# Optimization experiments

Measured on AMD Instinct MI355X. Metric: run time of the kernel, lower is better.

The kernel has to match this reference:

```python
"""Hybrid decoder layer with Hymba-style parallel head groups: an RWKV-7 time-mixing group and a native-sparse-attention (NSA) group share one pre-RMSNorm, one combined input projection and one output projection. A dense SwiGLU FFN follows, with a final RMSNorm.

Inputs:  x (BATCH, SEQ, D_MODEL) float32, positions (BATCH, SEQ) int32 (absolute positions used for rotary), and per-layer weights stacked on a leading DEPTH axis.
Output:  (BATCH, SEQ, D_MODEL).
"""
import jax, jax.numpy as jnp
from jax import lax

D_MODEL = 1024
BATCH = 2
SEQ = 16384
DEPTH = 1

R_HEADS = 8
R_HEAD_DIM = 64
R_WIDTH = R_HEADS * R_HEAD_DIM
DECAY_LORA = 64
ICLR_LORA = 64
GATE_LORA = 160
LNX_EPS = 64e-5
R_COLS = 3 * R_WIDTH + DECAY_LORA + ICLR_LORA + GATE_LORA
N_Q_HEADS = 8
N_KV_HEADS = 2
GQA = N_Q_HEADS // N_KV_HEADS
HEAD_DIM = 64
N_WIDTH = N_Q_HEADS * HEAD_DIM
KV_WIDTH = N_KV_HEADS * HEAD_DIM
N_COLS = N_WIDTH + 6 * KV_WIDTH + 3 * N_Q_HEADS
CMP_BLOCK = 32
CMP_STRIDE = 16
CMP_HIDDEN = 256
SEL_BLOCK = 64
SEL_TOPK = 16
WINDOW = 512
Q_BLOCK = 128
ROPE_THETA = 500000.0
ROT_DIM = HEAD_DIM // 4
IN_COLS = R_COLS + N_COLS
MIX_WIDTH = R_WIDTH + N_WIDTH
D_FF = ((8 * D_MODEL + 3 * 256 - 1) // (3 * 256)) * 256
NORM_EPS = 1e-6
MASK = -1e30
FORCE = 1e6


def rms_norm(x, g):
    xf = x.astype(jnp.float32)
    y = xf * lax.rsqrt(jnp.mean(xf * xf, axis=-1, keepdims=True) + NORM_EPS)
    return (y * g.astype(jnp.float32)).astype(x.dtype)


def partial_rope(x, pos):
    half = ROT_DIM // 2
    inv_freq = jnp.power(jnp.float32(ROPE_THETA), -jnp.arange(half, dtype=jnp.float32) * 2.0 / ROT_DIM)
    ang = pos.astype(jnp.float32)[..., None] * inv_freq
    cos = jnp.cos(ang)[:, :, None, :]
    sin = jnp.sin(ang)[:, :, None, :]
    xf = x.astype(jnp.float32)
    x1 = xf[..., :half]
    x2 = xf[..., half:ROT_DIM]
    out = jnp.concatenate([x1 * cos - x2 * sin, x2 * cos + x1 * sin, xf[..., ROT_DIM:]], axis=-1)
    return out.astype(x.dtype)


def rwkv7_group(cols, mu_shift, w0, w2, a0, a2, g2, k_k, k_a, r_k, lnx_w, lnx_b):
    """RWKV-7 time mixing on its slice of the combined projection. cols: (B, S, R_COLS)."""
    B, S, _ = cols.shape
    f32 = jnp.float32
    prev = jnp.pad(cols, ((0, 0), (1, 0), (0, 0)))[:, :-1]
    cols = cols + (prev - cols) * mu_shift
    o = 0
    r = cols[..., o:o + R_WIDTH]; o += R_WIDTH
    k = cols[..., o:o + R_WIDTH]; o += R_WIDTH
    v = cols[..., o:o + R_WIDTH]; o += R_WIDTH
    w_lat = cols[..., o:o + DECAY_LORA]; o += DECAY_LORA
    a_lat = cols[..., o:o + ICLR_LORA]; o += ICLR_LORA
    g_lat = cols[..., o:o + GATE_LORA]

    w = -jax.nn.softplus(-(w0 + jnp.tanh(w_lat) @ w2).astype(f32)) - 0.5
    decay = jnp.exp(-jnp.exp(w))
    a = jax.nn.sigmoid((a0 + a_lat @ a2).astype(f32))
    g = jax.nn.sigmoid(g_lat) @ g2
    kk = (k * k_k).astype(f32)
    k_mod = k.astype(f32) * (1.0 + (a - 1.0) * k_a.astype(f32))

    heads = lambda t: t.astype(f32).reshape(B, S, R_HEADS, R_HEAD_DIM)
    kk = heads(kk)
    kk = kk / jnp.maximum(jnp.sqrt(jnp.sum(kk * kk, axis=-1, keepdims=True)), 1e-12)
    rh, kh, vh, ah, wh = heads(r), heads(k_mod), heads(v), heads(a), heads(decay)

    def step(state, inp):
        r_t, w_t, k_t, v_t, an_t, b_t = inp
        sa = jnp.einsum('bhvk,bhk->bhv', state, an_t)
        state = state * w_t[:, :, None, :] + sa[..., None] * b_t[:, :, None, :] + v_t[..., None] * k_t[:, :, None, :]
        return state, jnp.einsum('bhvk,bhk->bhv', state, r_t)

    seq_first = lambda t: jnp.moveaxis(t, 1, 0)
    state0 = jnp.zeros((B, R_HEADS, R_HEAD_DIM, R_HEAD_DIM), f32)
    xs = (seq_first(rh), seq_first(wh), seq_first(kh), seq_first(vh), seq_first(-kk), seq_first(kk * ah))
    _, y = lax.scan(step, state0, xs)
    y = jnp.moveaxis(y, 0, 1)

    mean = jnp.mean(y, axis=-1, keepdims=True)
    var = jnp.mean(jnp.square(y - mean), axis=-1, keepdims=True)
    y = ((y - mean) * lax.rsqrt(var + LNX_EPS)).reshape(B, S, R_WIDTH) * lnx_w + lnx_b
    bonus = jnp.sum(rh * kh * r_k.astype(f32), axis=-1, keepdims=True) * vh
    y = (y + bonus.reshape(B, S, R_WIDTH)) * g
    return y.astype(cols.dtype)


def compress(t, pe, w1, b1, w2):
    """NSA compression: blocks of CMP_BLOCK tokens with stride CMP_STRIDE -> one token via an MLP
    with intra-block position embedding. t: (B, Hk, S, D) -> (B, Hk, n_cmp, D)."""
    B, Hk, S, D = t.shape
    n_blk = S // CMP_STRIDE
    n_sub = CMP_BLOCK // CMP_STRIDE
    n_cmp = n_blk - n_sub + 1
    blocks = t.reshape(B, Hk, n_blk, CMP_STRIDE, D)
    win = jnp.concatenate([blocks[:, :, i:i + n_cmp] for i in range(n_sub)], axis=3)
    win = (win + pe).reshape(B, Hk, n_cmp, CMP_BLOCK * D)
    return jax.nn.silu(win @ w1 + b1) @ w2


def nsa_group(cols, positions, pe_k, wk1, bk1, wk2, pe_v, wv1, bv1, wv2):
    """Native sparse attention on its slice of the combined projection. cols: (B, S, N_COLS)."""
    B, S, _ = cols.shape
    f32 = jnp.float32
    scale = HEAD_DIM ** -0.5
    q = partial_rope(cols[..., :N_WIDTH].reshape(B, S, N_Q_HEADS, HEAD_DIM), positions)
    q = q.reshape(B, S, N_KV_HEADS, GQA, HEAD_DIM).transpose(0, 2, 3, 1, 4)

    def kv(i, rope):
        o = N_WIDTH + i * KV_WIDTH
        t = cols[..., o:o + KV_WIDTH].reshape(B, S, N_KV_HEADS, HEAD_DIM)
        if rope:
            t = partial_rope(t, positions)
        return t.transpose(0, 2, 1, 3)

    k_cmp, v_cmp = kv(0, False), kv(1, False)
    k_slc, v_slc = kv(2, True), kv(3, True)
    k_win, v_win = kv(4, True), kv(5, True)
    gates = jax.nn.sigmoid(cols[..., N_WIDTH + 6 * KV_WIDTH:].reshape(B, S, N_KV_HEADS, GQA, 3))
    gates = gates.transpose(0, 2, 3, 1, 4)

    kc = compress(k_cmp, pe_k, wk1, bk1, wk2)
    vc = compress(v_cmp, pe_v, wv1, bv1, wv2)
    n_cmp = kc.shape[2]
    pos_c = positions[:, CMP_BLOCK - 1::CMP_STRIDE][:, :n_cmp]
    kc = partial_rope(kc.transpose(0, 2, 1, 3), pos_c).transpose(0, 2, 1, 3)
    cmp_end = jnp.arange(n_cmp) * CMP_STRIDE + CMP_BLOCK - 1

    n_sel = S // SEL_BLOCK
    n_top = min(SEL_TOPK, n_sel)
    ks_blocks = k_slc.reshape(B, N_KV_HEADS, n_sel, SEL_BLOCK, HEAD_DIM)
    vs_blocks = v_slc.reshape(B, N_KV_HEADS, n_sel, SEL_BLOCK, HEAD_DIM)
    c_start = jnp.arange(n_cmp)[:, None] * CMP_STRIDE
    s_start = jnp.arange(n_sel)[None, :] * SEL_BLOCK
    cover = ((c_start < s_start + SEL_BLOCK) & (c_start + CMP_BLOCK > s_start)).astype(f32)
    sel_ids = jnp.arange(n_sel)
    bidx = jnp.arange(B)[:, None, None, None]
    hidx = jnp.arange(N_KV_HEADS)[None, :, None, None]

    kw_pad = jnp.pad(k_win, ((0, 0), (0, 0), (WINDOW, 0), (0, 0)))
    vw_pad = jnp.pad(v_win, ((0, 0), (0, 0), (WINDOW, 0), (0, 0)))

    def q_block(qb):
        start = qb * Q_BLOCK
        t = start + jnp.arange(Q_BLOCK)
        qq = lax.dynamic_slice_in_dim(q, start, Q_BLOCK, axis=3)
        gg = lax.dynamic_slice_in_dim(gates, start, Q_BLOCK, axis=3)

        s = jnp.einsum('bkgqd,bknd->bkgqn', qq, kc).astype(f32) * scale
        valid = cmp_end[None, :] <= t[:, None]
        p = jax.nn.softmax(jnp.where(valid, s, MASK), axis=-1)
        p = jnp.where(valid, p, 0.0)
        o_cmp = jnp.einsum('bkgqn,bknd->bkgqd', p.astype(vc.dtype), vc)

        imp = jnp.sum(p, axis=2) @ cover
        cur = t // SEL_BLOCK
        forced = (sel_ids[None] == 0) | (sel_ids[None] == cur[:, None]) | (sel_ids[None] == cur[:, None] - 1)
        score = jnp.where(forced, FORCE, jnp.where(sel_ids[None] <= cur[:, None], imp, MASK))
        _, idx = lax.top_k(score, n_top)
        k_sel = ks_blocks[bidx, hidx, idx]
        v_sel = vs_blocks[bidx, hidx, idx]
        tok = idx[..., None] * SEL_BLOCK + jnp.arange(SEL_BLOCK)
        valid = (tok <= t[:, None, None])[:, :, None]
        s = jnp.einsum('bkgqd,bkqjld->bkgqjl', qq, k_sel).astype(f32) * scale
        s = jnp.where(valid, s, MASK).reshape(B, N_KV_HEADS, GQA, Q_BLOCK, n_top * SEL_BLOCK)
        p = jax.nn.softmax(s, axis=-1).reshape(B, N_KV_HEADS, GQA, Q_BLOCK, n_top, SEL_BLOCK)
        o_sel = jnp.einsum('bkgqjl,bkqjld->bkgqd', p.astype(v_sel.dtype), v_sel)

        kw = lax.dynamic_slice_in_dim(kw_pad, start, WINDOW + Q_BLOCK, axis=2)
        vw = lax.dynamic_slice_in_dim(vw_pad, start, WINDOW + Q_BLOCK, axis=2)
        kpos = start - WINDOW + jnp.arange(WINDOW + Q_BLOCK)
        valid = (kpos[None] <= t[:, None]) & (kpos[None] > t[:, None] - WINDOW) & (kpos[None] >= 0)
        s = jnp.einsum('bkgqd,bksd->bkgqs', qq, kw).astype(f32) * scale
        p = jax.nn.softmax(jnp.where(valid, s, MASK), axis=-1)
        o_win = jnp.einsum('bkgqs,bksd->bkgqd', p.astype(vw.dtype), vw)

        o = gg[..., 0:1] * o_cmp + gg[..., 1:2] * o_sel + gg[..., 2:3] * o_win
        return o.astype(cols.dtype)

    out = lax.map(q_block, jnp.arange(S // Q_BLOCK))
    out = jnp.moveaxis(out, 0, 3).reshape(B, N_KV_HEADS, GQA, S, HEAD_DIM)
    return out.transpose(0, 3, 1, 2, 4).reshape(B, S, N_WIDTH)


def swiglu(x, w_gate, w_up, w_down):
    return (jax.nn.silu(x @ w_gate) * (x @ w_up)) @ w_down


def setup_inputs(seed: int = 0) -> dict:
    key = jax.random.key(seed)
    ks = iter(jax.random.split(key, 40))
    f32 = jnp.float32
    L = DEPTH
    nrm = lambda shape, s: jax.random.normal(next(ks), shape, f32) * s
    uni = lambda shape, lo, hi: jax.random.uniform(next(ks), shape, f32, lo, hi)
    x = nrm((BATCH, SEQ, D_MODEL), 1.0)
    positions = (jax.random.randint(next(ks), (BATCH, 1), 0, 4096, jnp.int32)
                 + jnp.arange(SEQ, dtype=jnp.int32)[None, :])
    return {
        "x": x,
        "positions": positions,
        "norm_mix": 1.0 + nrm((L, D_MODEL), 0.02),
        "w_in": nrm((L, D_MODEL, IN_COLS), D_MODEL ** -0.5),
        "mu_shift": uni((L, R_COLS), 0.0, 1.0),
        "w0": uni((L, R_WIDTH), -6.0, -1.0),
        "w2": nrm((L, DECAY_LORA, R_WIDTH), 0.1),
        "a0": nrm((L, R_WIDTH), 0.1),
        "a2": nrm((L, ICLR_LORA, R_WIDTH), 0.1),
        "g2": nrm((L, GATE_LORA, R_WIDTH), GATE_LORA ** -0.5),
        "k_k": 0.85 + nrm((L, R_WIDTH), 0.05),
        "k_a": 1.0 + nrm((L, R_WIDTH), 0.05),
        "r_k": nrm((L, R_HEADS, R_HEAD_DIM), 0.1),
        "lnx_w": 1.0 + nrm((L, R_WIDTH), 0.02),
        "lnx_b": nrm((L, R_WIDTH), 0.01),
        "pe_k": nrm((L, CMP_BLOCK, HEAD_DIM), 0.1),
        "wk1": nrm((L, CMP_BLOCK * HEAD_DIM, CMP_HIDDEN), (CMP_BLOCK * HEAD_DIM) ** -0.5),
        "bk1": nrm((L, CMP_HIDDEN), 0.01),
        "wk2": nrm((L, CMP_HIDDEN, HEAD_DIM), CMP_HIDDEN ** -0.5),
        "pe_v": nrm((L, CMP_BLOCK, HEAD_DIM), 0.1),
        "wv1": nrm((L, CMP_BLOCK * HEAD_DIM, CMP_HIDDEN), (CMP_BLOCK * HEAD_DIM) ** -0.5),
        "bv1": nrm((L, CMP_HIDDEN), 0.01),
        "wv2": nrm((L, CMP_HIDDEN, HEAD_DIM), CMP_HIDDEN ** -0.5),
        "w_out": nrm((L, MIX_WIDTH, D_MODEL), MIX_WIDTH ** -0.5),
        "norm_ffn": 1.0 + nrm((L, D_MODEL), 0.02),
        "w_gate": nrm((L, D_MODEL, D_FF), D_MODEL ** -0.5),
        "w_up": nrm((L, D_MODEL, D_FF), D_MODEL ** -0.5),
        "w_down": nrm((L, D_FF, D_MODEL), D_FF ** -0.5),
        "norm_final": 1.0 + nrm((D_MODEL,), 0.02),
    }


def reference(x, positions, norm_mix, w_in, mu_shift, w0, w2, a0, a2, g2, k_k, k_a, r_k, lnx_w, lnx_b,
              pe_k, wk1, bk1, wk2, pe_v, wv1, bv1, wv2, w_out, norm_ffn, w_gate, w_up, w_down, norm_final):
    h = x
    for l in range(DEPTH):
        xn = rms_norm(h, norm_mix[l])
        proj = xn @ w_in[l]
        y_r = rwkv7_group(proj[..., :R_COLS], mu_shift[l], w0[l], w2[l], a0[l], a2[l], g2[l],
                          k_k[l], k_a[l], r_k[l], lnx_w[l], lnx_b[l])
        y_n = nsa_group(proj[..., R_COLS:], positions, pe_k[l], wk1[l], bk1[l], wk2[l],
                        pe_v[l], wv1[l], bv1[l], wv2[l])
        h = h + jnp.concatenate([y_r, y_n], axis=-1) @ w_out[l]
        h = h + swiglu(rms_norm(h, norm_ffn[l]), w_gate[l], w_up[l], w_down[l])
    return rms_norm(h, norm_final)
```

## Files before the change

### kernel.hip

```cpp
#include <hip/hip_runtime.h>
#include <hip/hip_cooperative_groups.h>
#include <cstdio>
namespace cg = cooperative_groups;

#ifndef MK_SINGLE
#define MK_SINGLE 1
#endif

#define DI __device__ __forceinline__
typedef unsigned short bf16_t;
typedef short bf16x8 __attribute__((ext_vector_type(8)));
typedef float f32x16 __attribute__((ext_vector_type(16)));
typedef __bf16 bf2_t __attribute__((ext_vector_type(2)));
typedef float f2_t __attribute__((ext_vector_type(2)));

constexpr int T_ = 32768, S_ = 16384;
constexpr int PLD = 3200;
constexpr int QC = 1856, KVC = 2368, GC = 3136;
constexpr int DFF = 2816;
constexpr int NTHR = 256;
constexpr float QSC = 0.125f * 1.4426950408889634f;

#define MFMA32(a, b, c) __builtin_amdgcn_mfma_f32_32x32x16_bf16((a), (b), (c), 0, 0, 0)

DI unsigned pack2(float a, float b) { f2_t v = {a, b}; return __builtin_bit_cast(unsigned, __builtin_convertvector(v, bf2_t)); }
DI float bflo(unsigned u) { return __uint_as_float(u << 16); }
DI float bfhi(unsigned u) { return __uint_as_float(u & 0xffff0000u); }
DI bf16_t f2bf(float a) { return (bf16_t)(pack2(a, 0.f) & 0xffffu); }
DI void unpack8(const uint4& u, float (&f)[8]) {
    f[0] = bflo(u.x); f[1] = bfhi(u.x); f[2] = bflo(u.y); f[3] = bfhi(u.y);
    f[4] = bflo(u.z); f[5] = bfhi(u.z); f[6] = bflo(u.w); f[7] = bfhi(u.w);
}
DI uint4 pack8(const float (&f)[8]) { uint4 u; u.x = pack2(f[0], f[1]); u.y = pack2(f[2], f[3]); u.z = pack2(f[4], f[5]); u.w = pack2(f[6], f[7]); return u; }
DI float wave_sum(float v) {
#pragma unroll
    for (int o = 32; o; o >>= 1) v += __shfl_xor(v, o);
    return v;
}
DI float sigmoidf_(float x) { return 1.f / (1.f + __expf(-x)); }
DI int crow(int reg, int h) { return (reg & 3) + 8 * (reg >> 2) + 4 * h; }

struct P {
    const float* x; const int* pos; const float *norm_mix, *w_in, *mu, *w0, *w2, *a0, *a2, *g2, *k_k, *k_a, *r_k, *lnx_w, *lnx_b,
        *pe_k, *wk1, *bk1, *wk2, *pe_v, *wv1, *bv1, *wv2, *w_out, *norm_ffn, *w_gate, *w_up, *w_down, *norm_final;
    float* out;
    bf16_t *WinT, *WoutT, *WguT, *WdnT, *w2T, *a2T, *g2T, *w1T, *wc2T;
    float *b1p, *cosT, *sinT;
    unsigned* counter; unsigned* bar;
    bf16_t *A, *proj, *stream;
    bf16_t* gbuf; float* yraw; bf16_t *vT, *hid, *kc, *vcT;
};

DI float tr_val(const P& p, int job, int k, int n) {
    switch (job) {
    case 0: { int c = n < 1824 ? n : ((n >= 1856 && n < 3160) ? n - 32 : -1); return c >= 0 ? p.w_in[(size_t)k * 3128 + c] : 0.f; }
    case 1: return p.w_out[k * 1024 + n];
    case 2: { int q = n >> 6, r = n & 63; return r < 32 ? p.w_gate[(size_t)k * DFF + q * 32 + r] : p.w_up[(size_t)k * DFF + q * 32 + r - 32]; }
    case 3: return p.w_down[(size_t)k * 1024 + n];
    case 4: return p.w2[k * 512 + n];
    case 5: return p.a2[k * 512 + n];
    case 6: return p.g2[k * 512 + n];
    case 7: return p.wk1[k * 256 + n];
    case 8: return p.wv1[k * 256 + n];
    case 9: return n < 64 ? p.wk2[k * 64 + n] : 0.f;
    default: return n < 64 ? p.wv2[k * 64 + n] : 0.f;
    }
}
DI void tr_item(const P& p, int it, float* tile) {
    int job, K, N; bf16_t* dst;
    if (it < 800) { job = 0; K = 1024; N = 3200; dst = p.WinT; }
    else if (it < 1056) { job = 1; it -= 800; K = 1024; N = 1024; dst = p.WoutT; }
    else if (it < 2464) { job = 2; it -= 1056; K = 1024; N = 5632; dst = p.WguT; }
    else if (it < 3168) { job = 3; it -= 2464; K = 2816; N = 1024; dst = p.WdnT; }
    else if (it < 3176) { job = 4; it -= 3168; K = 64; N = 512; dst = p.w2T; }
    else if (it < 3184) { job = 5; it -= 3176; K = 64; N = 512; dst = p.a2T; }
    else if (it < 3208) { job = 6; it -= 3184; K = 160; N = 512; dst = p.g2T; }
    else if (it < 3336) { job = 7; it -= 3208; K = 2048; N = 256; dst = p.w1T; }
    else if (it < 3464) { job = 8; it -= 3336; K = 2048; N = 256; dst = p.w1T + 256 * 2048; }
    else if (it < 3472) { job = 9; it -= 3464; K = 256; N = 128; dst = p.wc2T; }
    else { job = 10; it -= 3472; K = 256; N = 128; dst = p.wc2T + 128 * 256; }
    const int nt = N >> 6;
    const int k0 = (it / nt) * 64, n0 = (it % nt) * 64;
    const int tid = threadIdx.x;
    __syncthreads();
#pragma unroll 4
    for (int i = 0; i < 16; ++i) {
        const int kk = i * 4 + (tid >> 6), nn = tid & 63;
        tile[kk * 65 + nn] = (k0 + kk < K) ? tr_val(p, job, k0 + kk, n0 + nn) : 0.f;
    }
    __syncthreads();
#pragma unroll 4
    for (int i = 0; i < 16; ++i) {
        const int nn = i * 4 + (tid >> 6), kk = tid & 63;
        if (k0 + kk < K) dst[(size_t)(n0 + nn) * K + k0 + kk] = f2bf(tile[kk * 65 + nn]);
    }
}
DI void b1_item(const P& p, int idx) {
    const int kv = idx >> 4, jc = idx & 15, tid = threadIdx.x;
    const float* pe = kv ? p.pe_v : p.pe_k; const float* w1 = kv ? p.wv1 : p.wk1; const float* b1 = kv ? p.bv1 : p.bk1;
    const int j = jc * 16 + (tid >> 4), kl = tid & 15;
    float s = 0.f;
    for (int i = 0; i < 128; ++i) { const int k = kl + 16 * i; s += pe[k] * w1[k * 256 + j]; }
    s += __shfl_xor(s, 1); s += __shfl_xor(s, 2); s += __shfl_xor(s, 4); s += __shfl_xor(s, 8);
    if (kl == 0) p.b1p[kv * 256 + j] = b1[j] + s;
}
DI void sincos_d(float ang, float& c, float& s) {
    double x = (double)ang;
    const double TWO_PI = 6.283185307179586476925286766559;
    double n = __builtin_rint(x * (1.0 / TWO_PI));
    double r = x - n * TWO_PI;
    double q = r * 0.25;
    double q2 = q * q;
    double sn = q * (1.0 + q2 * (-1.0 / 6 + q2 * (1.0 / 120 + q2 * (-1.0 / 5040 + q2 * (1.0 / 362880 + q2 * (-1.0 / 39916800 + q2 * (1.0 / 6227020800.0)))))));
    double cs = 1.0 + q2 * (-0.5 + q2 * (1.0 / 24 + q2 * (-1.0 / 720 + q2 * (1.0 / 40320 + q2 * (-1.0 / 3628800 + q2 * (1.0 / 479001600.0))))));
    double s2 = 2 * sn * cs, c2 = 1 - 2 * sn * sn;
    double s4 = 2 * s2 * c2, c4 = 1 - 2 * s2 * s2;
    c = (float)c4; s = (float)s4;
}
DI void cs_item(const P& p, int idx) {
    const int e = idx * 256 + threadIdx.x, tok = e >> 3, f = e & 7;
    const float invf[8] = {1.000000000e+00f, 1.939227432e-01f, 3.760603070e-02f, 7.292664610e-03f, 1.414213562e-03f, 2.742481884e-04f, 5.318295734e-05f, 1.031338525e-05f};
    float iv = invf[0];
#pragma unroll
    for (int i = 1; i < 8; ++i) iv = (f == i) ? invf[i] : iv;
    const float ang = (float)p.pos[tok] * iv;
    float c, s; sincos_d(ang, c, s);
    p.cosT[e] = c; p.sinT[e] = s;
}
DI void rms_item(const float* src, const float* g, bf16_t* dst, int idx) {
    const int row = idx * 4 + (threadIdx.x >> 6), lane = threadIdx.x & 63;
    const float4* sp = (const float4*)(src + (size_t)row * 1024);
    float4 v[4]; float ss = 0.f;
#pragma unroll
    for (int i = 0; i < 4; ++i) { v[i] = sp[lane + 64 * i]; ss += v[i].x * v[i].x + v[i].y * v[i].y + v[i].z * v[i].z + v[i].w * v[i].w; }
    ss = wave_sum(ss);
    const float rs = rsqrtf(ss * (1.f / 1024.f) + 1e-6f);
#pragma unroll
    for (int i = 0; i < 4; ++i) {
        const float4 gv = ((const float4*)g)[lane + 64 * i];
        uint2 o; o.x = pack2(v[i].x * rs * gv.x, v[i].y * rs * gv.y); o.y = pack2(v[i].z * rs * gv.z, v[i].w * rs * gv.w);
        *(uint2*)(dst + (size_t)row * 1024 + (lane + 64 * i) * 4) = o;
    }
}
DI void phase0(const P& p, char* smem) {
    if (blockIdx.x == 0 && threadIdx.x == 0) *p.counter = 0u;
    constexpr int NTR = 3480, NB1 = 32, NCS = 1024, NXN = 8192;
    for (int it = blockIdx.x; it < NTR + NB1 + NCS + NXN; it += gridDim.x) {
        if (it < NTR) tr_item(p, it, (float*)smem);
        else if (it < NTR + NB1) b1_item(p, it - NTR);
        else if (it < NTR + NB1 + NCS) cs_item(p, it - NTR - NB1);
        else rms_item(p.x, p.norm_mix, p.A, it - NTR - NB1 - NCS);
    }
}

struct AFPlain { const bf16_t* A; int lda; DI uint4 load(int row, int k) const { return *(const uint4*)(A + (size_t)row * lda + k); } };
struct AFCmp {
    const bf16_t* base;
    DI uint4 load(int r, int k) const { int tok = 16 * r + (k >> 6); tok = tok < S_ ? tok : S_ - 1; return *(const uint4*)(base + (size_t)tok * PLD + (k & 63)); }
};

template <class AF, class EPI>
DI void gemm_tile(const AF af, const bf16_t* __restrict__ Bt, const int K, const int m0, const int n0, const EPI epi, char* smem) {
    bf16_t* sA = (bf16_t*)smem; bf16_t* sB = sA + 128 * 72;
    const int tid = threadIdx.x, wave = tid >> 6, lane = tid & 63, wm = wave >> 1, wn = wave & 1, rr = lane & 31, hh = lane >> 5;
    f32x16 acc[2][2];
#pragma unroll
    for (int a = 0; a < 2; ++a)
#pragma unroll
        for (int b = 0; b < 2; ++b)
#pragma unroll
            for (int i = 0; i < 16; ++i) acc[a][b][i] = 0.f;
    const int lrow = tid >> 3, lk = (tid & 7) * 8;
#define GLOAD(KO) \
    ra0 = af.load(m0 + lrow, (KO) + lk); ra1 = af.load(m0 + lrow + 32, (KO) + lk); ra2 = af.load(m0 + lrow + 64, (KO) + lk); ra3 = af.load(m0 + lrow + 96, (KO) + lk); \
    rb0 = *(const uint4*)(Bt + (size_t)(lrow) * K + (KO) + lk); rb1 = *(const uint4*)(Bt + (size_t)(lrow + 32) * K + (KO) + lk); \
    rb2 = *(const uint4*)(Bt + (size_t)(lrow + 64) * K + (KO) + lk); rb3 = *(const uint4*)(Bt + (size_t)(lrow + 96) * K + (KO) + lk);
    uint4 ra0, ra1, ra2, ra3, rb0, rb1, rb2, rb3;
    GLOAD(0)
#pragma unroll 1
    for (int k0 = 0; k0 < K; k0 += 64) {
        __syncthreads();
        *(uint4*)&sA[(lrow) * 72 + lk] = ra0; *(uint4*)&sA[(lrow + 32) * 72 + lk] = ra1; *(uint4*)&sA[(lrow + 64) * 72 + lk] = ra2; *(uint4*)&sA[(lrow + 96) * 72 + lk] = ra3;
        *(uint4*)&sB[(lrow) * 72 + lk] = rb0; *(uint4*)&sB[(lrow + 32) * 72 + lk] = rb1; *(uint4*)&sB[(lrow + 64) * 72 + lk] = rb2; *(uint4*)&sB[(lrow + 96) * 72 + lk] = rb3;
        __syncthreads();
        if (k0 + 64 < K) { GLOAD(k0 + 64) }
#pragma unroll
        for (int ks = 0; ks < 4; ++ks) {
            bf16x8 tf[2], wf[2];
#pragma unroll
            for (int t = 0; t < 2; ++t) tf[t] = *(const bf16x8*)&sA[(wm * 64 + t * 32 + rr) * 72 + ks * 16 + hh * 8];
#pragma unroll
            for (int w = 0; w < 2; ++w) wf[w] = *(const bf16x8*)&sB[(wn * 64 + w * 32 + rr) * 72 + ks * 16 + hh * 8];
#pragma unroll
            for (int w = 0; w < 2; ++w)
#pragma unroll
                for (int t = 0; t < 2; ++t) acc[w][t] = MFMA32(wf[w], tf[t], acc[w][t]);
        }
    }
#undef GLOAD
    epi(acc, m0 + wm * 64, n0 + wn * 64, lane);
}

struct EpiProj {
    bf16_t* C;
    DI void operator()(const f32x16 (&acc)[2][2], int rowbase, int colbase, int lane) const {
        const int rr = lane & 31, hh = lane >> 5;
#pragma unroll
        for (int w = 0; w < 2; ++w)
#pragma unroll
            for (int t = 0; t < 2; ++t)
#pragma unroll
                for (int j = 0; j < 4; ++j) {
                    uint2 o; o.x = pack2(acc[w][t][4 * j], acc[w][t][4 * j + 1]); o.y = pack2(acc[w][t][4 * j + 2], acc[w][t][4 * j + 3]);
                    *(uint2*)(C + (size_t)(rowbase + t * 32 + rr) * PLD + colbase + w * 32 + j * 8 + hh * 4) = o;
                }
    }
};
struct EpiHid {
    bf16_t* H; const float* bias;
    DI void operator()(const f32x16 (&acc)[2][2], int rowbase, int colbase, int lane) const {
        const int rr = lane & 31, hh = lane >> 5;
#pragma unroll
        for (int w = 0; w < 2; ++w)
#pragma unroll
            for (int t = 0; t < 2; ++t)
#pragma unroll
                for (int j = 0; j < 4; ++j) {
                    const int col = colbase + w * 32 + j * 8 + hh * 4;
                    const float4 bv = *(const float4*)(bias + col);
                    float v0 = acc[w][t][4 * j] + bv.x, v1 = acc[w][t][4 * j + 1] + bv.y, v2 = acc[w][t][4 * j + 2] + bv.z, v3 = acc[w][t][4 * j + 3] + bv.w;
                    v0 *= sigmoidf_(v0); v1 *= sigmoidf_(v1); v2 *= sigmoidf_(v2); v3 *= sigmoidf_(v3);
                    uint2 o; o.x = pack2(v0, v1); o.y = pack2(v2, v3);
                    *(uint2*)(H + (size_t)(rowbase + t * 32 + rr) * 256 + col) = o;
                }
    }
};
struct EpiKc {
    bf16_t* kc; const float *cosT, *sinT; int tokbase;
    DI void operator()(const f32x16 (&acc)[2][2], int rowbase, int colbase, int lane) const {
        if (colbase != 0) return;
        const int rr = lane & 31, hh = lane >> 5;
#pragma unroll
        for (int t = 0; t < 2; ++t) {
            const int r = rowbase + t * 32 + rr;
            int tk = 31 + 16 * r; tk = tk < S_ ? tk : S_ - 1;
            const float4 c = *(const float4*)(cosT + (size_t)(tokbase + tk) * 8 + hh * 4), s = *(const float4*)(sinT + (size_t)(tokbase + tk) * 8 + hh * 4);
            bf16_t* kp = kc + (size_t)r * 64 + hh * 4;
            const float a0 = acc[0][t][0], a1 = acc[0][t][1], a2 = acc[0][t][2], a3 = acc[0][t][3];
            const float b0 = acc[0][t][4], b1 = acc[0][t][5], b2 = acc[0][t][6], b3 = acc[0][t][7];
            uint2 o;
            o.x = pack2(a0 * c.x - b0 * s.x, a1 * c.y - b1 * s.y); o.y = pack2(a2 * c.z - b2 * s.z, a3 * c.w - b3 * s.w);
            *(uint2*)(kp) = o;
            o.x = pack2(b0 * c.x + a0 * s.x, b1 * c.y + a1 * s.y); o.y = pack2(b2 * c.z + a2 * s.z, b3 * c.w + a3 * s.w);
            *(uint2*)(kp + 8) = o;
#pragma unroll
            for (int j = 2; j < 4; ++j) {
                o.x = pack2(acc[0][t][4 * j], acc[0][t][4 * j + 1]); o.y = pack2(acc[0][t][4 * j + 2], acc[0][t][4 * j + 3]);
                *(uint2*)(kp + j * 8) = o;
            }
#pragma unroll
            for (int j = 0; j < 4; ++j) {
                o.x = pack2(acc[1][t][4 * j], acc[1][t][4 * j + 1]); o.y = pack2(acc[1][t][4 * j + 2], acc[1][t][4 * j + 3]);
                *(uint2*)(kp + 32 + j * 8) = o;
            }
        }
    }
};
struct EpiVc {
    bf16_t* vcT; char* smem;
    DI void operator()(const f32x16 (&acc)[2][2], int rowbase, int colbase, int lane) const {
        const int rr = lane & 31, hh = lane >> 5;
        bf16_t* tl = (bf16_t*)smem;
        __syncthreads();
        if (colbase == 0) {
            const int rl = rowbase & 127;
#pragma unroll
            for (int w = 0; w < 2; ++w)
#pragma unroll
                for (int t = 0; t < 2; ++t)
#pragma unroll
                    for (int i = 0; i < 16; ++i) tl[(w * 32 + crow(i, hh)) * 136 + rl + t * 32 + rr] = f2bf(acc[w][t][i]);
        }
        __syncthreads();
        const int m0 = rowbase & ~127;
#pragma unroll
        for (int i = 0; i < 4; ++i) {
            const int c = threadIdx.x + i * 256, d = c >> 4, ch = c & 15;
            *(uint4*)(vcT + (size_t)d * 1024 + m0 + ch * 8) = *(const uint4*)&tl[d * 136 + ch * 8];
        }
    }
};
struct EpiOut {
    float* out; const float* x;
    DI void operator()(const f32x16 (&acc)[2][2], int rowbase, int colbase, int lane) const {
        const int rr = lane & 31, hh = lane >> 5;
#pragma unroll
        for (int w = 0; w < 2; ++w)
#pragma unroll
            for (int t = 0; t < 2; ++t)
#pragma unroll
                for (int j = 0; j < 4; ++j) {
                    const size_t o = (size_t)(rowbase + t * 32 + rr) * 1024 + colbase + w * 32 + j * 8 + hh * 4;
                    float4 xv = *(const float4*)(x + o);
                    xv.x += acc[w][t][4 * j]; xv.y += acc[w][t][4 * j + 1]; xv.z += acc[w][t][4 * j + 2]; xv.w += acc[w][t][4 * j + 3];
                    *(float4*)(out + o) = xv;
                }
    }
};
struct EpiFfn1 {
    bf16_t* act;
    DI void operator()(const f32x16 (&acc)[2][2], int rowbase, int colbase, int lane) const {
        const int rr = lane & 31, hh = lane >> 5;
        const int cb = (colbase >> 6) * 32;
#pragma unroll
        for (int t = 0; t < 2; ++t)
#pragma unroll
            for (int j = 0; j < 4; ++j) {
                float v[4];
#pragma unroll
                for (int i = 0; i < 4; ++i) { const float g = acc[0][t][4 * j + i], u = acc[1][t][4 * j + i]; v[i] = g * sigmoidf_(g) * u; }
                uint2 o; o.x = pack2(v[0], v[1]); o.y = pack2(v[2], v[3]);
                *(uint2*)(act + (size_t)(rowbase + t * 32 + rr) * DFF + cb + j * 8 + hh * 4) = o;
            }
    }
};

DI void rwkv_prep(const P& p, int idx, char* smem) {
    const int tile = idx >> 3, h = idx & 7, tt0 = tile * 32;
    const int tid = threadIdx.x, wave = tid >> 6, lane = tid & 63, rr = lane & 31, hh = lane >> 5;
    bf16_t* lat = (bf16_t*)smem;
    float* res = (float*)(smem + 32 * 296 * 2);
    __syncthreads();
    for (int c = tid; c < 32 * 36; c += NTHR) {
        const int tok = c / 36, ch = c - tok * 36, gi = tt0 + tok, col = 1536 + ch * 8;
        const uint4 cu = *(const uint4*)(p.proj + (size_t)gi * PLD + col);
        uint4 pv = make_uint4(0, 0, 0, 0);
        if ((gi & (S_ - 1)) != 0) pv = *(const uint4*)(p.proj + (size_t)(gi - 1) * PLD + col);
        float a[8], b[8]; unpack8(cu, a); unpack8(pv, b);
        const float4 m0 = *(const float4*)(p.mu + col), m1 = *(const float4*)(p.mu + col + 4);
        const float mu[8] = {m0.x, m0.y, m0.z, m0.w, m1.x, m1.y, m1.z, m1.w};
#pragma unroll
        for (int e = 0; e < 8; ++e) {
            float x = a[e] + (b[e] - a[e]) * mu[e];
            if (ch < 8) x = 1.f - 2.f / (1.f + __expf(2.f * x)); else if (ch >= 16) x = sigmoidf_(x);
            a[e] = x;
        }
        *(uint4*)&lat[tok * 296 + ch * 8] = pack8(a);
    }
    __syncthreads();
    if (wave < 2) {
        const int mt = wave;
        f32x16 aw, aa;
#pragma unroll
        for (int i = 0; i < 16; ++i) { aw[i] = 0.f; aa[i] = 0.f; }
#pragma unroll
        for (int ks = 0; ks < 4; ++ks) {
            const bf16x8 wf = *(const bf16x8*)(p.w2T + (size_t)(h * 64 + mt * 32 + rr) * 64 + ks * 16 + hh * 8);
            const bf16x8 af = *(const bf16x8*)(p.a2T + (size_t)(h * 64 + mt * 32 + rr) * 64 + ks * 16 + hh * 8);
            const bf16x8 l0 = *(const bf16x8*)&lat[rr * 296 + ks * 16 + hh * 8];
            const bf16x8 l1 = *(const bf16x8*)&lat[rr * 296 + 64 + ks * 16 + hh * 8];
            aw = MFMA32(wf, l0, aw); aa = MFMA32(af, l1, aa);
        }
#pragma unroll
        for (int j = 0; j < 4; ++j) {
            *(float4*)&res[(0 * 32 + rr) * 64 + mt * 32 + j * 8 + hh * 4] = make_float4(aw[4 * j], aw[4 * j + 1], aw[4 * j + 2], aw[4 * j + 3]);
            *(float4*)&res[(1 * 32 + rr) * 64 + mt * 32 + j * 8 + hh * 4] = make_float4(aa[4 * j], aa[4 * j + 1], aa[4 * j + 2], aa[4 * j + 3]);
        }
    } else {
        const int mt = wave - 2;
        f32x16 ag;
#pragma unroll
        for (int i = 0; i < 16; ++i) ag[i] = 0.f;
#pragma unroll
        for (int ks = 0; ks < 10; ++ks) {
            const bf16x8 gf = *(const bf16x8*)(p.g2T + (size_t)(h * 64 + mt * 32 + rr) * 160 + ks * 16 + hh * 8);
            const bf16x8 l2 = *(const bf16x8*)&lat[rr * 296 + 128 + ks * 16 + hh * 8];
            ag = MFMA32(gf, l2, ag);
        }
#pragma unroll
        for (int j = 0; j < 4; ++j)
            *(float4*)&res[(2 * 32 + rr) * 64 + mt * 32 + j * 8 + hh * 4] = make_float4(ag[4 * j], ag[4 * j + 1], ag[4 * j + 2], ag[4 * j + 3]);
    }
    __syncthreads();
    {
        const int tok = tid >> 3, cgp = tid & 7, gi = tt0 + tok, b = gi >> 14, s = gi & (S_ - 1), cb = h * 64 + cgp * 8;
        const bool first = (s == 0);
        float r[8], k[8], v[8];
        {
            float a[8], pb[8];
            const bf16_t* pr = p.proj + (size_t)gi * PLD;
#pragma unroll
            for (int q = 0; q < 3; ++q) {
                const int col = q * 512 + cb;
                unpack8(*(const uint4*)(pr + col), a);
                if (first) {
#pragma unroll
                    for (int e = 0; e < 8; ++e) pb[e] = 0.f;
                } else unpack8(*(const uint4*)(pr - PLD + col), pb);
                const float4 m0 = *(const float4*)(p.mu + col), m1 = *(const float4*)(p.mu + col + 4);
                const float mu[8] = {m0.x, m0.y, m0.z, m0.w, m1.x, m1.y, m1.z, m1.w};
#pragma unroll
                for (int e = 0; e < 8; ++e) {
                    const float x = a[e] + (pb[e] - a[e]) * mu[e];
                    if (q == 0) r[e] = x; else if (q == 1) k[e] = x; else v[e] = x;
                }
            }
        }
        float om[8], av[8], gg[8], kk[8], km[8], bb[8];
        float ss = 0.f;
#pragma unroll
        for (int e = 0; e < 8; ++e) {
            const float wp = res[(0 * 32 + tok) * 64 + cgp * 8 + e] + p.w0[cb + e];
            const float z = -wp;
            const float sp = fmaxf(z, 0.f) + __logf(1.f + __expf(-fabsf(z)));
            const float w = -sp - 0.5f;
            om[e] = 1.f - __expf(-__expf(w));
            av[e] = sigmoidf_(res[(1 * 32 + tok) * 64 + cgp * 8 + e] + p.a0[cb + e]);
            gg[e] = res[(2 * 32 + tok) * 64 + cgp * 8 + e];
            kk[e] = k[e] * p.k_k[cb + e];
            ss += kk[e] * kk[e];
            km[e] = k[e] * (1.f + (av[e] - 1.f) * p.k_a[cb + e]);
        }
        ss += __shfl_xor(ss, 1); ss += __shfl_xor(ss, 2); ss += __shfl_xor(ss, 4);
        const float inv = 1.f / fmaxf(sqrtf(ss), 1e-12f);
#pragma unroll
        for (int e = 0; e < 8; ++e) { kk[e] *= inv; bb[e] = kk[e] * av[e]; }
        bf16_t* sp = p.stream + ((size_t)((b * 8 + h) * S_ + s) * 6) * 64 + cgp * 8;
        *(uint4*)(sp) = pack8(om); *(uint4*)(sp + 64) = pack8(km); *(uint4*)(sp + 128) = pack8(kk);
        *(uint4*)(sp + 192) = pack8(bb); *(uint4*)(sp + 256) = pack8(r); *(uint4*)(sp + 320) = pack8(v);
        *(uint4*)(p.gbuf + (size_t)gi * 512 + cb) = pack8(gg);
    }
}

DI void rope_item(const P& p, int idx, char* smem) {
    const int tt0 = idx * 64, tid = threadIdx.x;
    bf16_t* vtile = (bf16_t*)smem;
    __syncthreads();
#pragma unroll 1
    for (int it = 0; it < 2; ++it) {
        const int item = tid + it * 256, tok = item >> 3, head = item & 7, gi = tt0 + tok;
        bf16_t* ptr = p.proj + (size_t)gi * PLD + QC + head * 64;
        const float4 c0 = *(const float4*)(p.cosT + (size_t)gi * 8), c1 = *(const float4*)(p.cosT + (size_t)gi * 8 + 4);
        const float4 s0 = *(const float4*)(p.sinT + (size_t)gi * 8), s1 = *(const float4*)(p.sinT + (size_t)gi * 8 + 4);
        const float cc[8] = {c0.x, c0.y, c0.z, c0.w, c1.x, c1.y, c1.z, c1.w}, sn[8] = {s0.x, s0.y, s0.z, s0.w, s1.x, s1.y, s1.z, s1.w};
        float a[8], b[8];
        unpack8(*(const uint4*)ptr, a); unpack8(*(const uint4*)(ptr + 8), b);
#pragma unroll
        for (int e = 0; e < 8; ++e) { const float x1 = a[e], x2 = b[e]; a[e] = (x1 * cc[e] - x2 * sn[e]) * QSC; b[e] = (x2 * cc[e] + x1 * sn[e]) * QSC; }
        *(uint4*)ptr = pack8(a); *(uint4*)(ptr + 8) = pack8(b);
#pragma unroll
        for (int q = 2; q < 8; ++q) {
            unpack8(*(const uint4*)(ptr + q * 8), a);
#pragma unroll
            for (int e = 0; e < 8; ++e) a[e] *= QSC;
            *(uint4*)(ptr + q * 8) = pack8(a);
        }
    }
    {
        const int tok = tid >> 2, sel = (tid >> 1) & 1, hk = tid & 1, gi = tt0 + tok;
        const float4 c0 = *(const float4*)(p.cosT + (size_t)gi * 8), c1 = *(const float4*)(p.cosT + (size_t)gi * 8 + 4);
        const float4 s0 = *(const float4*)(p.sinT + (size_t)gi * 8), s1 = *(const float4*)(p.sinT + (size_t)gi * 8 + 4);
        const float cc[8] = {c0.x, c0.y, c0.z, c0.w, c1.x, c1.y, c1.z, c1.w}, sn[8] = {s0.x, s0.y, s0.z, s0.w, s1.x, s1.y, s1.z, s1.w};
        float a[8], b[8];
        {
            bf16_t* ptr = p.proj + (size_t)gi * PLD + KVC + (sel ? 4 : 2) * 128 + hk * 64;
            unpack8(*(const uint4*)ptr, a); unpack8(*(const uint4*)(ptr + 8), b);
#pragma unroll
            for (int e = 0; e < 8; ++e) { const float x1 = a[e], x2 = b[e]; a[e] = x1 * cc[e] - x2 * sn[e]; b[e] = x2 * cc[e] + x1 * sn[e]; }
            *(uint4*)ptr = pack8(a); *(uint4*)(ptr + 8) = pack8(b);
        }
        {
            const bf16_t* ptr = p.proj + (size_t)gi * PLD + KVC + (sel ? 5 : 3) * 128 + hk * 64;
            bf16_t* vt = vtile + (size_t)((sel * 2 + hk) * 64) * 72 + tok;
            unpack8(*(const uint4*)ptr, a); unpack8(*(const uint4*)(ptr + 8), b);
#pragma unroll
            for (int e = 0; e < 8; ++e) { const float x1 = a[e], x2 = b[e]; a[e] = x1 * cc[e] - x2 * sn[e]; b[e] = x2 * cc[e] + x1 * sn[e]; }
#pragma unroll
            for (int e = 0; e < 8; ++e) { vt[e * 72] = f2bf(a[e]); vt[(8 + e) * 72] = f2bf(b[e]); }
#pragma unroll
            for (int q = 2; q < 8; ++q) {
                const uint4 u = *(const uint4*)(ptr + q * 8);
                const unsigned w[4] = {u.x, u.y, u.z, u.w};
#pragma unroll
                for (int e = 0; e < 4; ++e) { vt[(q * 8 + 2 * e) * 72] = (bf16_t)(w[e] & 0xffffu); vt[(q * 8 + 2 * e + 1) * 72] = (bf16_t)(w[e] >> 16); }
            }
        }
    }
    __syncthreads();
    const int b = tt0 >> 14, s0 = tt0 & (S_ - 1);
#pragma unroll
    for (int i = 0; i < 8; ++i) {
        const int c = tid + i * 256, grp = c >> 9, d = (c >> 3) & 63, ch = c & 7, sel = grp >> 1, hk = grp & 1;
        const uint4 u = *(const uint4*)&vtile[(size_t)(grp * 64 + d) * 72 + ch * 8];
        *(uint4*)(p.vT + ((size_t)((sel * 4 + b * 2 + hk) * 64 + d)) * S_ + s0 + ch * 8) = u;
    }
}

DI void phase2(const P& p, char* smem) {
    for (int it = blockIdx.x; it < 128 + 512 + 8192; it += gridDim.x) {
        if (it < 128) {
            const int kv = it >> 6, bhk = (it >> 4) & 3, mt = (it >> 1) & 7, nt = it & 1, b = bhk >> 1, hk = bhk & 1;
            AFCmp af{p.proj + (size_t)(b * S_) * PLD + KVC + kv * 128 + hk * 64};
            EpiHid ep{p.hid + (size_t)((kv * 4 + bhk) * 1024) * 256, p.b1p + kv * 256};
            gemm_tile(af, p.w1T + (size_t)(kv * 256 + nt * 128) * 2048, 2048, mt * 128, nt * 128, ep, smem);
        } else if (it < 640) rope_item(p, it - 128, smem);
        else rwkv_prep(p, it - 640, smem);
    }
}
DI void phase3(const P& p, char* smem) {
    for (int it = blockIdx.x; it < 64; it += gridDim.x) {
        const int kv = it >> 5, bhk = (it >> 3) & 3, mt = it & 7, b = bhk >> 1;
        AFPlain af{p.hid + (size_t)((kv * 4 + bhk) * 1024) * 256, 256};
        if (kv == 0) { EpiKc ep{p.kc + (size_t)bhk * 1024 * 64, p.cosT, p.sinT, b * S_}; gemm_tile(af, p.wc2T, 256, mt * 128, 0, ep, smem); }
        else { EpiVc ep{p.vcT + (size_t)bhk * 64 * 1024, smem}; gemm_tile(af, p.wc2T + 128 * 256, 256, mt * 128, 0, ep, smem); }
    }
}

template <int CTRL> DI float dpp_add(float x) { return x + __int_as_float(__builtin_amdgcn_mov_dpp(__float_as_int(x), CTRL, 0xF, 0xF, true)); }
DI float red16(float x) { x = dpp_add<0xB1>(x); x = dpp_add<0x4E>(x); x = dpp_add<0x141>(x); x = dpp_add<0x140>(x); return x; }

DI void cvt_store(const uint4 u, const bool isom, float* d) {
    float f0 = bflo(u.x), f1 = bfhi(u.x), f2 = bflo(u.y), f3 = bfhi(u.y), f4 = bflo(u.z), f5 = bfhi(u.z), f6 = bflo(u.w), f7 = bfhi(u.w);
    if (isom) { f0 = 1.f - f0; f1 = 1.f - f1; f2 = 1.f - f2; f3 = 1.f - f3; f4 = 1.f - f4; f5 = 1.f - f5; f6 = 1.f - f6; f7 = 1.f - f7; }
    *(float4*)d = make_float4(f0, f1, f2, f3); *(float4*)(d + 4) = make_float4(f4, f5, f6, f7);
}
DI void scan_unit(const P& p, int su, char* smem) {
    const int xcd = su & 7, kq = su >> 3, bh = xcd * 2 + (kq >> 3), oct = kq & 7, b = bh >> 3, h = bh & 7;
    const int tid = threadIdx.x, wave = tid >> 6, lane = tid & 63;
    float* buf = (float*)smem;
    float* ypb = (float*)(smem + 49152);
    const bf16_t* sbase = p.stream + (size_t)bh * S_ * 384;
    __syncthreads();
#pragma unroll
    for (int i = 0; i < 3; ++i) { const int ci = tid + i * 256; cvt_store(*(const uint4*)(sbase + (size_t)ci * 8), (ci % 48) < 8, buf + ci * 8); }
    __syncthreads();
    if (wave < 2) {
        const int rl = lane >> 4, ks = lane & 15, row = oct * 8 + wave * 4 + rl;
        f2_t sA = {0.f, 0.f}, sB = {0.f, 0.f};
        __builtin_amdgcn_s_setprio(3);
        for (int c = 0; c < 1024; ++c) {
            const float* cb = buf + (c & 1) * 6144 + ks * 4;
            const float* vb = buf + (c & 1) * 6144 + 320 + row;
            float* yo = ypb + ((c & 1) * 2 + wave) * 1024 + lane;
            float4 dec = *(const float4*)(cb), km = *(const float4*)(cb + 64), kk = *(const float4*)(cb + 128), bb = *(const float4*)(cb + 192), rv = *(const float4*)(cb + 256);
            float v = vb[0];
#pragma unroll
            for (int st = 0; st < 16; ++st) {
                float4 ndec = dec, nkm = km, nkk = kk, nbb = bb, nrv = rv; float nv = v;
                if (st < 15) {
                    const float* rec = cb + (st + 1) * 384;
                    ndec = *(const float4*)(rec); nkm = *(const float4*)(rec + 64); nkk = *(const float4*)(rec + 128); nbb = *(const float4*)(rec + 192); nrv = *(const float4*)(rec + 256);
                    nv = vb[(st + 1) * 384];
                }
                const f2_t vv = {v, v};
                const f2_t d01 = {dec.x, dec.y}, d23 = {dec.z, dec.w}, m01 = {km.x, km.y}, m23 = {km.z, km.w};
                const f2_t k01 = {kk.x, kk.y}, k23 = {kk.z, kk.w}, b01 = {bb.x, bb.y}, b23 = {bb.z, bb.w}, r01 = {rv.x, rv.y}, r23 = {rv.z, rv.w};
                const f2_t tA = sA * d01 + vv * m01, tB = sB * d23 + vv * m23;
                f2_t pa = sA * k01; pa = sB * k23 + pa;
                const float sa = red16(pa.x + pa.y);
                const f2_t sav = {sa, sa};
                sA = tA - sav * b01; sB = tB - sav * b23;
                f2_t ya = sA * r01; ya = sB * r23 + ya;
                yo[st * 64] = ya.x + ya.y;
                dec = ndec; km = nkm; kk = nkk; bb = nbb; rv = nrv; v = nv;
            }
            __syncthreads();
        }
        __builtin_amdgcn_s_setprio(0);
    } else {
        const int ht = tid - 128;
        const int ystep = ht >> 3, r8 = ht & 7;
        float* yout = p.yraw + (size_t)(b * S_) * 512 + h * 64 + oct * 8 + r8;
        const float* ysrc = ypb + (r8 >> 2) * 1024 + ystep * 64 + (r8 & 3) * 16;
        uint4 ra0, ra1, ra2, ra3, ra4, ra5, rb0, rb1, rb2, rb3, rb4, rb5;
#define SLOAD(R, CH) { const bf16_t* sp_ = sbase + (size_t)(CH) * 6144 + (size_t)ht * 8; \
        R##0 = *(const uint4*)(sp_); R##1 = *(const uint4*)(sp_ + 1024); R##2 = *(const uint4*)(sp_ + 2048); R##3 = *(const uint4*)(sp_ + 3072); R##4 = *(const uint4*)(sp_ + 4096); R##5 = *(const uint4*)(sp_ + 5120); }
#define SSTORE(R, BI) { float* d_ = buf + (BI) * 6144 + ht * 8; const bool om_ = (ht % 48) < 8; \
        cvt_store(R##0, om_, d_); cvt_store(R##1, ((ht + 128) % 48) < 8, d_ + 1024); cvt_store(R##2, ((ht + 256) % 48) < 8, d_ + 2048); \
        cvt_store(R##3, ((ht + 384) % 48) < 8, d_ + 3072); cvt_store(R##4, ((ht + 512) % 48) < 8, d_ + 4096); cvt_store(R##5, ((ht + 640) % 48) < 8, d_ + 5120); }
#define YRED(C) { const float* ys_ = ysrc + ((C) & 1) * 2048; const float4 a_ = *(const float4*)ys_, b_ = *(const float4*)(ys_ + 4), c_ = *(const float4*)(ys_ + 8), d_ = *(const float4*)(ys_ + 12); \
        yout[(size_t)((C) * 16 + ystep) * 512] = ((a_.x + a_.y) + (a_.z + a_.w)) + ((b_.x + b_.y) + (b_.z + b_.w)) + ((c_.x + c_.y) + (c_.z + c_.w)) + ((d_.x + d_.y) + (d_.z + d_.w)); }
        SLOAD(ra, 1)
        for (int c = 0; c < 1024; c += 2) {
            if (c + 2 < 1024) SLOAD(rb, c + 2)
            SSTORE(ra, 1)
            if (c >= 1) YRED(c - 1)
            __syncthreads();
            if (c + 3 < 1024) SLOAD(ra, c + 3)
            if (c + 2 < 1024) SSTORE(rb, 0)
            YRED(c)
            __syncthreads();
        }
        YRED(1023)
#undef SLOAD
#undef SSTORE
#undef YRED
    }
}

struct AttnSmem {
    bf16_t k[64 * 72];
    bf16_t vt[64 * 68];
    float imp[32 * 256];
    unsigned selbits[32 * 8];
    unsigned wunion[4 * 8];
    unsigned bunion[8];
    int unit;
};

DI void attn_load(const bf16_t* kbase, int kstride, const bf16_t* vtbase, int vtstride, uint4 (&r)[4], int tid, bool needv) {
#pragma unroll
    for (int i = 0; i < 2; ++i) { const int c = tid + i * 256; r[i] = *(const uint4*)(kbase + (size_t)(c >> 3) * kstride + (c & 7) * 8); }
    if (needv) {
#pragma unroll
        for (int i = 0; i < 2; ++i) { const int c = tid + i * 256; r[2 + i] = *(const uint4*)(vtbase + (size_t)(c >> 3) * vtstride + (c & 7) * 8); }
    }
}
DI void attn_store(AttnSmem& sm, const uint4 (&r)[4], int tid, bool needv) {
#pragma unroll
    for (int i = 0; i < 2; ++i) { const int c = tid + i * 256; *(uint4*)&sm.k[(c >> 3) * 72 + (c & 7) * 8] = r[i]; }
    if (needv) {
#pragma unroll
        for (int i = 0; i < 2; ++i) {
            const int c = tid + i * 256; bf16_t* d = &sm.vt[(c >> 3) * 68 + (c & 7) * 8];
            *(uint2*)d = make_uint2(r[2 + i].x, r[2 + i].y); *(uint2*)(d + 4) = make_uint2(r[2 + i].z, r[2 + i].w);
        }
    }
}

template <int MODE, bool EM>
DI void attn_tile(AttnSmem& sm, const bf16x8 (&qf)[4], f32x16 (&o)[2], float& m, float& l, const float inv_l, const int lo, const int hi, const bool lane_on,
                  const int lane, const int tokl, const int jbase) {
    const int rr = lane & 31, hh = lane >> 5;
    f32x16 s[2];
#pragma unroll
    for (int mt = 0; mt < 2; ++mt) {
#pragma unroll
        for (int i = 0; i < 16; ++i) s[mt][i] = 0.f;
#pragma unroll
        for (int ks = 0; ks < 4; ++ks) {
            const bf16x8 kf = *(const bf16x8*)&sm.k[(mt * 32 + rr) * 72 + ks * 16 + hh * 8];
            s[mt] = MFMA32(kf, qf[ks], s[mt]);
        }
        asm volatile("" ::: "memory");
    }
    float mx = -1e30f;
    if (EM) {
        const int lo2 = lo - 4 * hh, hi2 = hi - 4 * hh;
#pragma unroll
        for (int mt = 0; mt < 2; ++mt)
#pragma unroll
            for (int i = 0; i < 16; ++i) {
                const int kc_ = mt * 32 + (i & 3) + 8 * (i >> 2);
                float v = s[mt][i];
                v = (kc_ >= lo2 && kc_ <= hi2) ? v : -1e30f;
                s[mt][i] = v; mx = fmaxf(mx, v);
            }
    } else {
#pragma unroll
        for (int mt = 0; mt < 2; ++mt)
#pragma unroll
            for (int i = 0; i < 16; ++i) mx = fmaxf(mx, s[mt][i]);
        mx = lane_on ? mx : -1e30f;
    }
    float mref = m;
    if (MODE != 2) {
        mx = fmaxf(mx, __shfl_xor(mx, 32));
        const float mnew = fmaxf(m, mx);
        const float alpha = __builtin_amdgcn_exp2f(m - mnew);
        m = mnew; mref = mnew;
        l *= alpha;
        if (MODE == 1) {
#pragma unroll
            for (int dt = 0; dt < 2; ++dt)
#pragma unroll
                for (int i = 0; i < 16; ++i) o[dt][i] *= alpha;
        }
    }
    if (!EM) mref = lane_on ? mref : 1e30f;
    float psum = 0.f;
#pragma unroll
    for (int mt = 0; mt < 2; ++mt)
#pragma unroll
        for (int i = 0; i < 16; ++i) {
            const float v = s[mt][i];
            float pv;
            if (EM) pv = (v > -1e29f) ? __builtin_amdgcn_exp2f(v - mref) : 0.f;
            else pv = __builtin_amdgcn_exp2f(v - mref);
            if (MODE == 2) pv *= inv_l;
            s[mt][i] = pv; psum += pv;
        }
    if (MODE != 2) l += psum;
    if (MODE == 0) return;
    if (MODE == 2) {
#pragma unroll
        for (int mt = 0; mt < 2; ++mt)
#pragma unroll
            for (int jj = 0; jj < 4; ++jj) {
                float q4 = (s[mt][4 * jj] + s[mt][4 * jj + 1]) + (s[mt][4 * jj + 2] + s[mt][4 * jj + 3]);
                float e3 = s[mt][4 * jj + 3];
                q4 += __shfl_xor(q4, 1); q4 += __shfl_xor(q4, 2);
                e3 += __shfl_xor(e3, 1); e3 += __shfl_xor(e3, 2);
                if ((rr & 3) == 0) {
                    const int j = jbase + mt * 8 + 2 * jj + hh;
                    atomicAdd(&sm.imp[tokl * 256 + j], q4);
                    if (j + 1 < 256) atomicAdd(&sm.imp[tokl * 256 + j + 1], e3);
                }
            }
    }
#pragma unroll
    for (int mt = 0; mt < 2; ++mt)
#pragma unroll
        for (int s2 = 0; s2 < 2; ++s2) {
            uint4 pu;
            pu.x = pack2(s[mt][8 * s2 + 0], s[mt][8 * s2 + 1]); pu.y = pack2(s[mt][8 * s2 + 2], s[mt][8 * s2 + 3]);
            pu.z = pack2(s[mt][8 * s2 + 4], s[mt][8 * s2 + 5]); pu.w = pack2(s[mt][8 * s2 + 6], s[mt][8 * s2 + 7]);
            const bf16x8 pf = __builtin_bit_cast(bf16x8, pu);
            asm volatile("" ::: "memory");
#pragma unroll
            for (int dt = 0; dt < 2; ++dt) {
                const bf16_t* vp = &sm.vt[(dt * 32 + rr) * 68 + mt * 32 + s2 * 16 + hh * 4];
                const uint2 v0 = *(const uint2*)vp, v1 = *(const uint2*)(vp + 8);
                const bf16x8 vf = __builtin_bit_cast(bf16x8, make_uint4(v0.x, v0.y, v1.x, v1.y));
                o[dt] = MFMA32(vf, pf, o[dt]);
            }
        }
}

DI unsigned wave_umax(unsigned v) {
#pragma unroll
    for (int o = 32; o; o >>= 1) { const unsigned t = (unsigned)__shfl_xor((int)v, o); v = v > t ? v : t; }
    return v;
}

DI void attn_unit(const P& p, int u, char* smem) {
    AttnSmem& sm = *(AttnSmem*)smem;
    const int tid = threadIdx.x, wave = tid >> 6, lane = tid & 63, rr = lane & 31, hh = lane >> 5;
    const int tile = 511 - (u >> 2), bhk = u & 3, b = bhk >> 1, hk = bhk & 1, t0 = tile * 32;
    const int tokl = wave * 8 + (rr >> 2), t = t0 + tokl, g = rr & 3, head = hk * 4 + g;
    const size_t tokg = (size_t)b * S_ + t;
    bf16x8 qf[4];
#pragma unroll
    for (int ks = 0; ks < 4; ++ks) qf[ks] = *(const bf16x8*)(p.proj + tokg * PLD + QC + head * 64 + ks * 16 + hh * 8);
    float gate[3];
#pragma unroll
    for (int i = 0; i < 3; ++i) gate[i] = sigmoidf_(__uint_as_float((unsigned)p.proj[tokg * PLD + GC + head * 3 + i] << 16));
#pragma unroll
    for (int i = 0; i < 8; ++i) *(float4*)&sm.imp[(tid + i * 256) * 4] = make_float4(0.f, 0.f, 0.f, 0.f);
    sm.selbits[tid] = 0u;
    f32x16 o[2];
#pragma unroll
    for (int dt = 0; dt < 2; ++dt)
#pragma unroll
        for (int i = 0; i < 16; ++i) o[dt][i] = 0.f;
    float* park = &sm.imp[wave * 2048 + lane];
    uint4 rg[4];
    const int ntc = (t0 >> 10) + 1;
    const int vmaxi = (t >= 31) ? ((t - 31) >> 4) : -1;
    const int twmin = t0 + wave * 8;
    const int wvmin = (twmin >= 31) ? ((twmin - 31) >> 4) : -1;
    const bf16_t* kcb = p.kc + (size_t)bhk * 1024 * 64;
    const bf16_t* vcb = p.vcT + (size_t)bhk * 64 * 1024;
    float m = -1e30f, l = 0.f;
    attn_load(kcb, 64, vcb, 1024, rg, tid, false);
    for (int j = 0; j < ntc; ++j) {
        __syncthreads();
        attn_store(sm, rg, tid, false);
        __syncthreads();
        if (j + 1 < ntc) attn_load(kcb + (size_t)(j + 1) * 64 * 64, 64, vcb, 1024, rg, tid, false);
        if (j * 64 + 63 <= wvmin) attn_tile<0, false>(sm, qf, o, m, l, 0.f, 0, 0, true, lane, tokl, 0);
        else attn_tile<0, true>(sm, qf, o, m, l, 0.f, 0, vmaxi - j * 64, true, lane, tokl, 0);
    }
    {
        const float lt = l + __shfl_xor(l, 32);
        const float inv_l = lt > 0.f ? 1.f / lt : 0.f;
        attn_load(kcb, 64, vcb, 1024, rg, tid, true);
        for (int j = 0; j < ntc; ++j) {
            __syncthreads();
            attn_store(sm, rg, tid, true);
            __syncthreads();
            if (j + 1 < ntc) attn_load(kcb + (size_t)(j + 1) * 64 * 64, 64, vcb + (j + 1) * 64, 1024, rg, tid, true);
            if (j * 64 + 63 <= wvmin) attn_tile<2, false>(sm, qf, o, m, l, inv_l, 0, 0, true, lane, tokl, j * 16);
            else attn_tile<2, true>(sm, qf, o, m, l, inv_l, 0, vmaxi - j * 64, true, lane, tokl, j * 16);
        }
    }
    __syncthreads();
    const int cur = t0 >> 6;
    for (int tk = 0; tk < 8; ++tk) {
        const int tl = wave * 8 + tk;
        const float* ip = &sm.imp[tl * 256];
        unsigned nib = 0u;
        if (cur <= 15) {
#pragma unroll
            for (int e = 0; e < 4; ++e) if (lane * 4 + e <= cur) nib |= 1u << e;
        } else {
            unsigned k0, k1, k2, k3;
            {
                const float4 iv = *(const float4*)(ip + lane * 4);
                const int j0 = lane * 4;
                k0 = (j0 >= 1 && j0 <= cur - 2) ? ((__float_as_uint(iv.x) & 0xFFFFFF00u) | (unsigned)(255 - j0)) : 0u;
                k1 = (j0 + 1 <= cur - 2) ? ((__float_as_uint(iv.y) & 0xFFFFFF00u) | (unsigned)(254 - j0)) : 0u;
                k2 = (j0 + 2 <= cur - 2) ? ((__float_as_uint(iv.z) & 0xFFFFFF00u) | (unsigned)(253 - j0)) : 0u;
                k3 = (j0 + 3 <= cur - 2) ? ((__float_as_uint(iv.w) & 0xFFFFFF00u) | (unsigned)(252 - j0)) : 0u;
#pragma unroll
                for (int e = 0; e < 4; ++e) { const int j = j0 + e; if (j == 0 || j == cur || j == cur - 1) nib |= 1u << e; }
            }
            for (int r = 0; r < 13; ++r) {
                unsigned lm = k0 > k1 ? k0 : k1; const unsigned lm2 = k2 > k3 ? k2 : k3; lm = lm > lm2 ? lm : lm2;
                const unsigned wm = wave_umax(lm);
                if (k0 == wm) { k0 = 0u; nib |= 1u; }
                if (k1 == wm) { k1 = 0u; nib |= 2u; }
                if (k2 == wm) { k2 = 0u; nib |= 4u; }
                if (k3 == wm) { k3 = 0u; nib |= 8u; }
            }
        }
        atomicOr(&sm.selbits[tl * 8 + (lane >> 3)], nib << ((lane & 7) * 4));
    }
    __syncthreads();
    if (tid < 32) {
        const int w = tid >> 3, d = tid & 7; unsigned uu = 0u;
#pragma unroll
        for (int k = 0; k < 8; ++k) uu |= sm.selbits[(w * 8 + k) * 8 + d];
        sm.wunion[w * 8 + d] = uu;
    }
    __syncthreads();
    if (tid < 8) sm.bunion[tid] = sm.wunion[tid] | sm.wunion[8 + tid] | sm.wunion[16 + tid] | sm.wunion[24 + tid];
    __syncthreads();
#pragma unroll
    for (int dt = 0; dt < 2; ++dt)
#pragma unroll
        for (int i = 0; i < 16; ++i) { park[(dt * 16 + i) * 64] = gate[0] * o[dt][i]; o[dt][i] = 0.f; }
    {
        const bf16_t* kb = p.proj + (size_t)(b * S_) * PLD + KVC + 2 * 128 + hk * 64;
        const bf16_t* vb = p.vT + (size_t)((0 * 4 + bhk) * 64) * S_;
        m = -1e30f; l = 0.f;
        auto nextj = [&](int j) -> int {
            ++j;
            while (j <= cur) {
                const unsigned w = sm.bunion[j >> 5] >> (j & 31);
                if (w) { j += __ffs((int)w) - 1; return j <= cur ? j : -1; }
                j = (j | 31) + 1;
            }
            return -1;
        };
        int j = nextj(-1);
        if (j >= 0) attn_load(kb + (size_t)j * 64 * PLD, PLD, vb + j * 64, S_, rg, tid, true);
        while (j >= 0) {
            __syncthreads();
            attn_store(sm, rg, tid, true);
            __syncthreads();
            const int jn = nextj(j);
            if (jn >= 0) attn_load(kb + (size_t)jn * 64 * PLD, PLD, vb + jn * 64, S_, rg, tid, true);
            if ((sm.wunion[wave * 8 + (j >> 5)] >> (j & 31)) & 1u) {
                const bool selme = (sm.selbits[tokl * 8 + (j >> 5)] >> (j & 31)) & 1u;
                if (j < cur) attn_tile<1, false>(sm, qf, o, m, l, 0.f, 0, 0, selme, lane, tokl, 0);
                else attn_tile<1, true>(sm, qf, o, m, l, 0.f, 0, selme ? t - j * 64 : -1, true, lane, tokl, 0);
            }
            j = jn;
        }
        const float lt = l + __shfl_xor(l, 32);
        const float sc = lt > 0.f ? gate[1] / lt : 0.f;
#pragma unroll
        for (int dt = 0; dt < 2; ++dt)
#pragma unroll
            for (int i = 0; i < 16; ++i) { park[(dt * 16 + i) * 64] += sc * o[dt][i]; o[dt][i] = 0.f; }
    }
    {
        const bf16_t* kb = p.proj + (size_t)(b * S_) * PLD + KVC + 4 * 128 + hk * 64;
        const bf16_t* vb = p.vT + (size_t)((1 * 4 + bhk) * 64) * S_;
        m = -1e30f; l = 0.f;
        const int jlo = (t0 >= 511) ? ((t0 - 511) >> 6) : 0, jhi = t0 >> 6;
        attn_load(kb + (size_t)jlo * 64 * PLD, PLD, vb + jlo * 64, S_, rg, tid, true);
        for (int j = jlo; j <= jhi; ++j) {
            __syncthreads();
            attn_store(sm, rg, tid, true);
            __syncthreads();
            if (j + 1 <= jhi) attn_load(kb + (size_t)(j + 1) * 64 * PLD, PLD, vb + (j + 1) * 64, S_, rg, tid, true);
            if (j * 64 >= twmin + 7 - 511 && j * 64 + 63 <= twmin) attn_tile<1, false>(sm, qf, o, m, l, 0.f, 0, 0, true, lane, tokl, 0);
            else attn_tile<1, true>(sm, qf, o, m, l, 0.f, t - 511 - j * 64, t - j * 64, true, lane, tokl, 0);
        }
        const float lt = l + __shfl_xor(l, 32);
        const float sc = lt > 0.f ? gate[2] / lt : 0.f;
#pragma unroll
        for (int dt = 0; dt < 2; ++dt)
#pragma unroll
            for (int i = 0; i < 16; ++i) o[dt][i] = park[(dt * 16 + i) * 64] + sc * o[dt][i];
    }
    bf16_t* mp = p.A + tokg * 1024 + 512 + head * 64;
#pragma unroll
    for (int dt = 0; dt < 2; ++dt)
#pragma unroll
        for (int jj = 0; jj < 4; ++jj) {
            uint2 ov; ov.x = pack2(o[dt][4 * jj], o[dt][4 * jj + 1]); ov.y = pack2(o[dt][4 * jj + 2], o[dt][4 * jj + 3]);
            *(uint2*)(mp + dt * 32 + jj * 8 + hh * 4) = ov;
        }
}

DI void phase4(const P& p, char* smem) {
    for (int su = blockIdx.x; su < 128; su += gridDim.x) scan_unit(p, su, smem);
    AttnSmem& sm = *(AttnSmem*)smem;
    while (true) {
        __syncthreads();
        if (threadIdx.x == 0) sm.unit = (int)atomicAdd(p.counter, 1u);
        __syncthreads();
        const int u = sm.unit;
        if (u >= 2048) break;
        attn_unit(p, u, smem);
    }
}

DI void phase4b(const P& p) {
    const int tid = threadIdx.x;
    for (int it = blockIdx.x; it < T_ / 4; it += gridDim.x) {
        const int gi = it * 4 + (tid >> 6), cgp = tid & 63, h = cgp >> 3, c8 = (cgp & 7) * 8, col = cgp * 8, b = gi >> 14, s = gi & (S_ - 1);
        const float4 y0 = *(const float4*)(p.yraw + (size_t)gi * 512 + col), y1 = *(const float4*)(p.yraw + (size_t)gi * 512 + col + 4);
        float y[8] = {y0.x, y0.y, y0.z, y0.w, y1.x, y1.y, y1.z, y1.w};
        const bf16_t* sp = p.stream + ((size_t)((b * 8 + h) * S_ + s) * 6) * 64 + c8;
        float km[8], r[8], v[8], gg[8];
        unpack8(*(const uint4*)(sp + 64), km); unpack8(*(const uint4*)(sp + 256), r); unpack8(*(const uint4*)(sp + 320), v);
        unpack8(*(const uint4*)(p.gbuf + (size_t)gi * 512 + col), gg);
        float sum = 0.f, bon = 0.f;
#pragma unroll
        for (int e = 0; e < 8; ++e) { sum += y[e]; bon += r[e] * km[e] * p.r_k[col + e]; }
        sum += __shfl_xor(sum, 1); sum += __shfl_xor(sum, 2); sum += __shfl_xor(sum, 4);
        bon += __shfl_xor(bon, 1); bon += __shfl_xor(bon, 2); bon += __shfl_xor(bon, 4);
        const float mean = sum * (1.f / 64.f);
        float var = 0.f;
#pragma unroll
        for (int e = 0; e < 8; ++e) { y[e] -= mean; var += y[e] * y[e]; }
        var += __shfl_xor(var, 1); var += __shfl_xor(var, 2); var += __shfl_xor(var, 4);
        const float rs = rsqrtf(var * (1.f / 64.f) + 64e-5f);
        float o[8];
#pragma unroll
        for (int e = 0; e < 8; ++e) o[e] = (y[e] * rs * p.lnx_w[col + e] + p.lnx_b[col + e] + bon * v[e]) * gg[e];
        *(uint4*)(p.A + (size_t)gi * 1024 + col) = pack8(o);
    }
}

struct EpiFfn2 {
    float* out;
    DI void operator()(const f32x16 (&acc)[2][2], int rowbase, int colbase, int lane) const {
        const int rr = lane & 31, hh = lane >> 5;
#pragma unroll
        for (int w = 0; w < 2; ++w)
#pragma unroll
            for (int t = 0; t < 2; ++t)
#pragma unroll
                for (int j = 0; j < 4; ++j) {
                    float4* o = (float4*)(out + (size_t)(rowbase + t * 32 + rr) * 1024 + colbase + w * 32 + j * 8 + hh * 4);
                    float4 xv = *o;
                    xv.x += acc[w][t][4 * j]; xv.y += acc[w][t][4 * j + 1]; xv.z += acc[w][t][4 * j + 2]; xv.w += acc[w][t][4 * j + 3];
                    *o = xv;
                }
    }
};

DI void final_item(float* io, const float* g, int idx) {
    const int row = idx * 4 + (threadIdx.x >> 6), lane = threadIdx.x & 63;
    float4* sp = (float4*)(io + (size_t)row * 1024);
    float4 v[4]; float ss = 0.f;
#pragma unroll
    for (int i = 0; i < 4; ++i) { v[i] = sp[lane + 64 * i]; ss += v[i].x * v[i].x + v[i].y * v[i].y + v[i].z * v[i].z + v[i].w * v[i].w; }
    ss = wave_sum(ss);
    const float rs = rsqrtf(ss * (1.f / 1024.f) + 1e-6f);
#pragma unroll
    for (int i = 0; i < 4; ++i) {
        const float4 gv = ((const float4*)g)[lane + 64 * i];
        sp[lane + 64 * i] = make_float4(v[i].x * rs * gv.x, v[i].y * rs * gv.y, v[i].z * rs * gv.z, v[i].w * rs * gv.w);
    }
}

DI void run_phase(const P& p, int ph, char* smem) {
    switch (ph) {
    case 0: phase0(p, smem); break;
    case 1:
        for (int it = blockIdx.x; it < 256 * 25; it += gridDim.x) {
            const int mt = it / 25, nt = it - mt * 25;
            gemm_tile(AFPlain{p.A, 1024}, p.WinT + (size_t)nt * 128 * 1024, 1024, mt * 128, nt * 128, EpiProj{p.proj}, smem);
        }
        break;
    case 2: phase2(p, smem); break;
    case 3: phase3(p, smem); break;
    case 4: phase4(p, smem); break;
    case 5: phase4b(p); break;
    case 6:
        for (int it = blockIdx.x; it < 256 * 8; it += gridDim.x) {
            const int mt = it >> 3, nt = it & 7;
            gemm_tile(AFPlain{p.A, 1024}, p.WoutT + (size_t)nt * 128 * 1024, 1024, mt * 128, nt * 128, EpiOut{p.out, p.x}, smem);
        }
        break;
    case 7:
        for (int it = blockIdx.x; it < T_ / 4; it += gridDim.x) rms_item(p.out, p.norm_ffn, p.A, it);
        break;
    case 8:
        for (int it = blockIdx.x; it < 256 * 44; it += gridDim.x) {
            const int mt = it / 44, nt = it - mt * 44;
            gemm_tile(AFPlain{p.A, 1024}, p.WguT + (size_t)nt * 128 * 1024, 1024, mt * 128, nt * 128, EpiFfn1{p.stream}, smem);
        }
        break;
    case 9:
        for (int it = blockIdx.x; it < 256 * 8; it += gridDim.x) {
            const int mt = it >> 3, nt = it & 7;
            gemm_tile(AFPlain{p.stream, DFF}, p.WdnT + (size_t)nt * 128 * DFF, DFF, mt * 128, nt * 128, EpiFfn2{p.out}, smem);
        }
        break;
    default:
        for (int it = blockIdx.x; it < T_ / 4; it += gridDim.x) final_item(p.out, p.norm_final, it);
        break;
    }
}
constexpr int NPHASE = 11;
constexpr int SMEM_BYTES = 65536;


#define XB_TMO      128
#define XB_XCNT(j)  (256  + 64 * (j))
#define XB_XSUB(j)  (1280 + 64 * (j))
#define XB_XGEN(j)  (2304 + 64 * (j))
#define XB_TOP      3328
#define XB_TOPGEN   3392
#define XCD_BAR_WORDS 3456
#define XB_SPIN_CAP (1u << 18)
#define LAS __attribute__((address_space(3)))
DI unsigned xb_ld(unsigned* p) { return __hip_atomic_load(p, __ATOMIC_RELAXED, __HIP_MEMORY_SCOPE_AGENT); }
DI unsigned xb_add(unsigned* p, unsigned v) { return __hip_atomic_fetch_add(p, v, __ATOMIC_RELAXED, __HIP_MEMORY_SCOPE_AGENT); }
DI unsigned xb_xcc_id() { return (unsigned)__builtin_amdgcn_s_getreg((3 << 11) | 20) & 0xFu; }
#define XB_SPIN(cond, bar) do { unsigned _sp = 0; while (cond) { __builtin_amdgcn_s_sleep(1); \
    if ((++_sp & 255u) == 0u) { if (xb_ld(&(bar)[XB_TMO])) break; if (_sp > XB_SPIN_CAP) { atomicAdd(&(bar)[XB_TMO], 1u); break; } } } } while (0)
struct XcdBarrier { unsigned* bar; unsigned x; volatile LAS unsigned* st; };
DI XcdBarrier xcd_barrier_post(unsigned* bar, volatile LAS unsigned* st) {
    XcdBarrier b; b.bar = bar; b.x = xb_xcc_id(); b.st = st;
    if (threadIdx.x == 0) (void)xb_add(&bar[XB_XCNT(b.x)], 1u);
    return b;
}
DI void xcd_barrier_complete(unsigned* bar, unsigned x, unsigned& nloc, unsigned& nx) {
    const unsigned G = gridDim.x * gridDim.y * gridDim.z;
    unsigned sum, cnt, mine, sp = 0u;
    for (;;) {
        sum = 0u; cnt = 0u; mine = 0u;
#pragma unroll
        for (unsigned j = 0; j < 16; ++j) { const unsigned c = xb_ld(&bar[XB_XCNT(j)]); sum += c; cnt += (c > 0u) ? 1u : 0u; mine = (j == x) ? c : mine; }
        if (sum == G) break;
        __builtin_amdgcn_s_sleep(1);
        if ((++sp & 255u) == 0u) { if (xb_ld(&bar[XB_TMO])) break; if (sp > XB_SPIN_CAP) { atomicAdd(&bar[XB_TMO], 1u); break; } }
    }
    nloc = mine > 0u ? mine : 1u; nx = cnt > 0u ? cnt : 1u;
}
DI void xcd_barrier(const XcdBarrier& b) {
    asm volatile("s_waitcnt vmcnt(0)" ::: "memory");
    __syncthreads();
    if (threadIdx.x == 0) {
        unsigned* bar = b.bar;
        __builtin_amdgcn_s_waitcnt(0);
        unsigned nloc = b.st[0], nx = b.st[1];
        if (nloc == 0u) { xcd_barrier_complete(bar, b.x, nloc, nx); b.st[0] = nloc; b.st[1] = nx; }
        const unsigned old = xb_add(&bar[XB_XSUB(b.x)], 1u);
        const unsigned gen = old / nloc;
        if (old + 1u == (gen + 1u) * nloc) {
            __builtin_amdgcn_fence(__ATOMIC_RELEASE, "agent");
            asm volatile("s_waitcnt vmcnt(0)" ::: "memory");
            const unsigned og = xb_add(&bar[XB_TOP], 1u);
            const unsigned tg = og / nx;
            if (og + 1u == (tg + 1u) * nx) xb_add(&bar[XB_TOPGEN], 1u);
            else XB_SPIN(xb_ld(&bar[XB_TOPGEN]) == tg, bar);
            __builtin_amdgcn_fence(__ATOMIC_ACQUIRE, "agent");
            xb_add(&bar[XB_XGEN(b.x)], 1u);
            asm volatile("s_waitcnt vmcnt(0)" ::: "memory");
        } else {
            XB_SPIN(xb_ld(&bar[XB_XGEN(b.x)]) == gen, bar);
            __builtin_amdgcn_fence(__ATOMIC_ACQUIRE, "agent");
            asm volatile("s_waitcnt vmcnt(0)" ::: "memory");
        }
    }
    __syncthreads();
}

__global__ void __launch_bounds__(NTHR, 2) mega_kernel(P p) {
    __shared__ __attribute__((aligned(16))) char smem[SMEM_BYTES];
    __shared__ uint4 xb_words;
    cg::grid_group grid = cg::this_grid();
    if (p.x == nullptr) grid.sync();
    if (threadIdx.x == 0) xb_words = make_uint4(0u, 0u, 0u, 0u);
    __syncthreads();
    const XcdBarrier xb = xcd_barrier_post(p.bar, (volatile LAS unsigned*)&xb_words);
    run_phase(p, 0, smem); xcd_barrier(xb);
    run_phase(p, 1, smem); xcd_barrier(xb);
    run_phase(p, 2, smem); xcd_barrier(xb);
    run_phase(p, 3, smem); xcd_barrier(xb);
    run_phase(p, 4, smem); xcd_barrier(xb);
    run_phase(p, 5, smem); xcd_barrier(xb);
    run_phase(p, 6, smem); xcd_barrier(xb);
    run_phase(p, 7, smem); xcd_barrier(xb);
    run_phase(p, 8, smem); xcd_barrier(xb);
    run_phase(p, 9, smem); xcd_barrier(xb);
    run_phase(p, 10, smem);
}
__global__ void __launch_bounds__(NTHR, 2) phase_kernel(P p, int ph) {
    __shared__ __attribute__((aligned(16))) char smem[SMEM_BYTES];
    run_phase(p, ph, smem);
}

extern "C" void kernel_launch(void* const* d_in, const int* in_sizes, int n_in, void* d_out, int out_size, void* d_ws, size_t ws_size,
                              hipStream_t stream) {
    P p{};
    p.x = (const float*)d_in[0]; p.pos = (const int*)d_in[1]; p.norm_mix = (const float*)d_in[2]; p.w_in = (const float*)d_in[3];
    p.mu = (const float*)d_in[4]; p.w0 = (const float*)d_in[5]; p.w2 = (const float*)d_in[6]; p.a0 = (const float*)d_in[7];
    p.a2 = (const float*)d_in[8]; p.g2 = (const float*)d_in[9]; p.k_k = (const float*)d_in[10]; p.k_a = (const float*)d_in[11];
    p.r_k = (const float*)d_in[12]; p.lnx_w = (const float*)d_in[13]; p.lnx_b = (const float*)d_in[14]; p.pe_k = (const float*)d_in[15];
    p.wk1 = (const float*)d_in[16]; p.bk1 = (const float*)d_in[17]; p.wk2 = (const float*)d_in[18]; p.pe_v = (const float*)d_in[19];
    p.wv1 = (const float*)d_in[20]; p.bv1 = (const float*)d_in[21]; p.wv2 = (const float*)d_in[22]; p.w_out = (const float*)d_in[23];
    p.norm_ffn = (const float*)d_in[24]; p.w_gate = (const float*)d_in[25]; p.w_up = (const float*)d_in[26]; p.w_down = (const float*)d_in[27];
    p.norm_final = (const float*)d_in[28];
    p.out = (float*)d_out;
    char* ws = (char*)d_ws;
    size_t off = 0;
    auto take = [&](size_t bytes) { char* r = ws + off; off += (bytes + 255) & ~(size_t)255; return r; };
    p.WinT = (bf16_t*)take((size_t)3200 * 1024 * 2);
    p.WoutT = (bf16_t*)take((size_t)1024 * 1024 * 2);
    p.WguT = (bf16_t*)take((size_t)5632 * 1024 * 2);
    p.WdnT = (bf16_t*)take((size_t)1024 * DFF * 2);
    p.w2T = (bf16_t*)take(512 * 64 * 2);
    p.a2T = (bf16_t*)take(512 * 64 * 2);
    p.g2T = (bf16_t*)take(512 * 160 * 2);
    p.w1T = (bf16_t*)take((size_t)2 * 256 * 2048 * 2);
    p.wc2T = (bf16_t*)take(2 * 128 * 256 * 2);
    p.b1p = (float*)take(512 * 4);
    p.cosT = (float*)take((size_t)T_ * 8 * 4);
    p.sinT = (float*)take((size_t)T_ * 8 * 4);
    p.counter = (unsigned*)take(256);
    p.bar = (unsigned*)take(XCD_BAR_WORDS * 4);
    off = (size_t)32 << 20;
    p.A = (bf16_t*)take((size_t)T_ * 1024 * 2);
    p.proj = (bf16_t*)take((size_t)T_ * PLD * 2);
    p.stream = (bf16_t*)take((size_t)T_ * 8 * 384 * 2);
    if (off > ws_size) fprintf(stderr, "workspace too small: need %zu have %zu\n", off, ws_size);
    char* ob = (char*)d_out;
    p.gbuf = (bf16_t*)ob;
    p.yraw = (float*)(ob + ((size_t)32 << 20));
    p.vT = (bf16_t*)(ob + ((size_t)96 << 20));
    p.hid = (bf16_t*)(ob + ((size_t)112 << 20));
    p.kc = (bf16_t*)(ob + ((size_t)116 << 20));
    p.vcT = (bf16_t*)(ob + ((size_t)116 << 20) + (512 << 10));
#if MK_SINGLE
    static int grid_blocks = 0;
    if (!grid_blocks) {
        int dev = 0, cus = 0, per_cu = 0;
        hipGetDevice(&dev);
        hipDeviceGetAttribute(&cus, hipDeviceAttributeMultiprocessorCount, dev);
        hipOccupancyMaxActiveBlocksPerMultiprocessor(&per_cu, mega_kernel, NTHR, 0);
        if (per_cu > 2) per_cu = 2;
        if (per_cu < 1) per_cu = 1;
        grid_blocks = cus * per_cu;
    }
    (void)hipMemsetAsync(p.bar, 0, XCD_BAR_WORDS * 4, stream);
    void* args[] = {&p};
    hipError_t e = hipLaunchCooperativeKernel((void*)mega_kernel, dim3(grid_blocks), dim3(NTHR), args, 0, stream);
    if (e != hipSuccess) fprintf(stderr, "cooperative launch failed: %s (grid %d)\n", hipGetErrorString(e), grid_blocks);
#else
    for (int ph = 0; ph < NPHASE; ++ph) phase_kernel<<<512, NTHR, 0, stream>>>(p, ph);
#endif
}
```

Measured before the change: 3.556 ms.

## Double-buffer GEMM LDS tiles, XCD-aware tile order, move attention Q to LDS

The GEMM tile loop now ping-pongs between two LDS buffers and keeps two register prefetch sets, so global loads overlap MFMA work with fewer barriers per K step. A new tile ordering assigns M-tiles per XCD when the grid has 512 blocks, aiming for better L2 reuse. Attention keeps Q fragments in shared memory and recomputes gates late to relieve register pressure. rwkv_prep loops over all eight heads inside one item instead of one head per item, and threadIdx reads go through an asm move. LDS grows to 73728 bytes, which may lower occupancy.

```diff
diff --git a/kernel.hip b/kernel.hip
--- a/kernel.hip
+++ b/kernel.hip
@@ -23,6 +23,7 @@
 
 #define MFMA32(a, b, c) __builtin_amdgcn_mfma_f32_32x32x16_bf16((a), (b), (c), 0, 0, 0)
 
+DI int tidx() { int r; asm volatile("v_mov_b32 %0, %1" : "=v"(r) : "v"(threadIdx.x)); return r; }
 DI unsigned pack2(float a, float b) { f2_t v = {a, b}; return __builtin_bit_cast(unsigned, __builtin_convertvector(v, bf2_t)); }
 DI float bflo(unsigned u) { return __uint_as_float(u << 16); }
 DI float bfhi(unsigned u) { return __uint_as_float(u & 0xffff0000u); }
@@ -81,7 +82,7 @@
     else { job = 10; it -= 3472; K = 256; N = 128; dst = p.wc2T + 128 * 256; }
     const int nt = N >> 6;
     const int k0 = (it / nt) * 64, n0 = (it % nt) * 64;
-    const int tid = threadIdx.x;
+    const int tid = tidx();
     __syncthreads();
 #pragma unroll 4
     for (int i = 0; i < 16; ++i) {
@@ -96,7 +97,7 @@
     }
 }
 DI void b1_item(const P& p, int idx) {
-    const int kv = idx >> 4, jc = idx & 15, tid = threadIdx.x;
+    const int kv = idx >> 4, jc = idx & 15, tid = tidx();
     const float* pe = kv ? p.pe_v : p.pe_k; const float* w1 = kv ? p.wv1 : p.wk1; const float* b1 = kv ? p.bv1 : p.bk1;
     const int j = jc * 16 + (tid >> 4), kl = tid & 15;
     float s = 0.f;
@@ -118,7 +119,7 @@
     c = (float)c4; s = (float)s4;
 }
 DI void cs_item(const P& p, int idx) {
-    const int e = idx * 256 + threadIdx.x, tok = e >> 3, f = e & 7;
+    const int e = idx * 256 + tidx(), tok = e >> 3, f = e & 7;
     const float invf[8] = {1.000000000e+00f, 1.939227432e-01f, 3.760603070e-02f, 7.292664610e-03f, 1.414213562e-03f, 2.742481884e-04f, 5.318295734e-05f, 1.031338525e-05f};
     float iv = invf[0];
 #pragma unroll
@@ -128,7 +129,7 @@
     p.cosT[e] = c; p.sinT[e] = s;
 }
 DI void rms_item(const float* src, const float* g, bf16_t* dst, int idx) {
-    const int row = idx * 4 + (threadIdx.x >> 6), lane = threadIdx.x & 63;
+    const int row = idx * 4 + (tidx() >> 6), lane = tidx() & 63;
     const float4* sp = (const float4*)(src + (size_t)row * 1024);
     float4 v[4]; float ss = 0.f;
 #pragma unroll
@@ -143,7 +144,7 @@
     }
 }
 DI void phase0(const P& p, char* smem) {
-    if (blockIdx.x == 0 && threadIdx.x == 0) *p.counter = 0u;
+    if (blockIdx.x == 0 && tidx() == 0) *p.counter = 0u;
     constexpr int NTR = 3480, NB1 = 32, NCS = 1024, NXN = 8192;
     for (int it = blockIdx.x; it < NTR + NB1 + NCS + NXN; it += gridDim.x) {
         if (it < NTR) tr_item(p, it, (float*)smem);
@@ -161,8 +162,7 @@
 
 template <class AF, class EPI>
 DI void gemm_tile(const AF af, const bf16_t* __restrict__ Bt, const int K, const int m0, const int n0, const EPI epi, char* smem) {
-    bf16_t* sA = (bf16_t*)smem; bf16_t* sB = sA + 128 * 72;
-    const int tid = threadIdx.x, wave = tid >> 6, lane = tid & 63, wm = wave >> 1, wn = wave & 1, rr = lane & 31, hh = lane >> 5;
+    const int tid = tidx(), wave = tid >> 6, lane = tid & 63, wm = wave >> 1, wn = wave & 1, rr = lane & 31, hh = lane >> 5;
     f32x16 acc[2][2];
 #pragma unroll
     for (int a = 0; a < 2; ++a)
@@ -171,33 +171,40 @@
 #pragma unroll
             for (int i = 0; i < 16; ++i) acc[a][b][i] = 0.f;
     const int lrow = tid >> 3, lk = (tid & 7) * 8;
-#define GLOAD(KO) \
-    ra0 = af.load(m0 + lrow, (KO) + lk); ra1 = af.load(m0 + lrow + 32, (KO) + lk); ra2 = af.load(m0 + lrow + 64, (KO) + lk); ra3 = af.load(m0 + lrow + 96, (KO) + lk); \
-    rb0 = *(const uint4*)(Bt + (size_t)(lrow) * K + (KO) + lk); rb1 = *(const uint4*)(Bt + (size_t)(lrow + 32) * K + (KO) + lk); \
-    rb2 = *(const uint4*)(Bt + (size_t)(lrow + 64) * K + (KO) + lk); rb3 = *(const uint4*)(Bt + (size_t)(lrow + 96) * K + (KO) + lk);
-    uint4 ra0, ra1, ra2, ra3, rb0, rb1, rb2, rb3;
-    GLOAD(0)
+#define GLOAD(R, KO) \
+    R##a0 = af.load(m0 + lrow, (KO) + lk); R##a1 = af.load(m0 + lrow + 32, (KO) + lk); R##a2 = af.load(m0 + lrow + 64, (KO) + lk); R##a3 = af.load(m0 + lrow + 96, (KO) + lk); \
+    R##b0 = *(const uint4*)(Bt + (size_t)(lrow) * K + (KO) + lk); R##b1 = *(const uint4*)(Bt + (size_t)(lrow + 32) * K + (KO) + lk); \
+    R##b2 = *(const uint4*)(Bt + (size_t)(lrow + 64) * K + (KO) + lk); R##b3 = *(const uint4*)(Bt + (size_t)(lrow + 96) * K + (KO) + lk);
+#define GSTORE(R, SA, SB) \
+    *(uint4*)&(SA)[(lrow) * 72 + lk] = R##a0; *(uint4*)&(SA)[(lrow + 32) * 72 + lk] = R##a1; *(uint4*)&(SA)[(lrow + 64) * 72 + lk] = R##a2; *(uint4*)&(SA)[(lrow + 96) * 72 + lk] = R##a3; \
+    *(uint4*)&(SB)[(lrow) * 72 + lk] = R##b0; *(uint4*)&(SB)[(lrow + 32) * 72 + lk] = R##b1; *(uint4*)&(SB)[(lrow + 64) * 72 + lk] = R##b2; *(uint4*)&(SB)[(lrow + 96) * 72 + lk] = R##b3;
+#define GCOMPUTE(SA, SB) \
+    _Pragma("unroll") for (int ks = 0; ks < 4; ++ks) { \
+        bf16x8 tf0 = *(const bf16x8*)&(SA)[(wm * 64 + rr) * 72 + ks * 16 + hh * 8], tf1 = *(const bf16x8*)&(SA)[(wm * 64 + 32 + rr) * 72 + ks * 16 + hh * 8]; \
+        bf16x8 wf0 = *(const bf16x8*)&(SB)[(wn * 64 + rr) * 72 + ks * 16 + hh * 8], wf1 = *(const bf16x8*)&(SB)[(wn * 64 + 32 + rr) * 72 + ks * 16 + hh * 8]; \
+        acc[0][0] = MFMA32(wf0, tf0, acc[0][0]); acc[0][1] = MFMA32(wf0, tf1, acc[0][1]); acc[1][0] = MFMA32(wf1, tf0, acc[1][0]); acc[1][1] = MFMA32(wf1, tf1, acc[1][1]); }
+    uint4 Xa0, Xa1, Xa2, Xa3, Xb0, Xb1, Xb2, Xb3, Ya0, Ya1, Ya2, Ya3, Yb0, Yb1, Yb2, Yb3;
+    bf16_t* const sA0 = (bf16_t*)smem; bf16_t* const sB0 = sA0 + 128 * 72; bf16_t* const sA1 = sB0 + 128 * 72; bf16_t* const sB1 = sA1 + 128 * 72;
+    GLOAD(X, 0)
+    GLOAD(Y, 64)
+    __syncthreads();
+    GSTORE(X, sA0, sB0)
+    __syncthreads();
 #pragma unroll 1
-    for (int k0 = 0; k0 < K; k0 += 64) {
+    for (int k0 = 0; k0 < K; k0 += 128) {
+        const bool more = (k0 + 128 < K);
+        if (more) { GLOAD(X, k0 + 128) }
+        GCOMPUTE(sA0, sB0)
+        GSTORE(Y, sA1, sB1)
         __syncthreads();
-        *(uint4*)&sA[(lrow) * 72 + lk] = ra0; *(uint4*)&sA[(lrow + 32) * 72 + lk] = ra1; *(uint4*)&sA[(lrow + 64) * 72 + lk] = ra2; *(uint4*)&sA[(lrow + 96) * 72 + lk] = ra3;
-        *(uint4*)&sB[(lrow) * 72 + lk] = rb0; *(uint4*)&sB[(lrow + 32) * 72 + lk] = rb1; *(uint4*)&sB[(lrow + 64) * 72 + lk] = rb2; *(uint4*)&sB[(lrow + 96) * 72 + lk] = rb3;
+        if (more) { GLOAD(Y, k0 + 192) }
+        GCOMPUTE(sA1, sB1)
+        if (more) { GSTORE(X, sA0, sB0) }
         __syncthreads();
-        if (k0 + 64 < K) { GLOAD(k0 + 64) }
-#pragma unroll
-        for (int ks = 0; ks < 4; ++ks) {
-            bf16x8 tf[2], wf[2];
-#pragma unroll
-            for (int t = 0; t < 2; ++t) tf[t] = *(const bf16x8*)&sA[(wm * 64 + t * 32 + rr) * 72 + ks * 16 + hh * 8];
-#pragma unroll
-            for (int w = 0; w < 2; ++w) wf[w] = *(const bf16x8*)&sB[(wn * 64 + w * 32 + rr) * 72 + ks * 16 + hh * 8];
-#pragma unroll
-            for (int w = 0; w < 2; ++w)
-#pragma unroll
-                for (int t = 0; t < 2; ++t) acc[w][t] = MFMA32(wf[w], tf[t], acc[w][t]);
-        }
     }
 #undef GLOAD
+#undef GSTORE
+#undef GCOMPUTE
     epi(acc, m0 + wm * 64, n0 + wn * 64, lane);
 }
 
@@ -285,7 +292,7 @@
         const int m0 = rowbase & ~127;
 #pragma unroll
         for (int i = 0; i < 4; ++i) {
-            const int c = threadIdx.x + i * 256, d = c >> 4, ch = c & 15;
+            const int c = tidx() + i * 256, d = c >> 4, ch = c & 15;
             *(uint4*)(vcT + (size_t)d * 1024 + m0 + ch * 8) = *(const uint4*)&tl[d * 136 + ch * 8];
         }
     }
@@ -326,8 +333,8 @@
 };
 
 DI void rwkv_prep(const P& p, int idx, char* smem) {
-    const int tile = idx >> 3, h = idx & 7, tt0 = tile * 32;
-    const int tid = threadIdx.x, wave = tid >> 6, lane = tid & 63, rr = lane & 31, hh = lane >> 5;
+    const int tile = idx, tt0 = tile * 32;
+    const int tid = tidx(), wave = tid >> 6, lane = tid & 63, rr = lane & 31, hh = lane >> 5;
     bf16_t* lat = (bf16_t*)smem;
     float* res = (float*)(smem + 32 * 296 * 2);
     __syncthreads();
@@ -348,6 +355,8 @@
         *(uint4*)&lat[tok * 296 + ch * 8] = pack8(a);
     }
     __syncthreads();
+#pragma unroll 1
+    for (int h = 0; h < 8; ++h) {
     if (wave < 2) {
         const int mt = wave;
         f32x16 aw, aa;
@@ -430,10 +439,12 @@
         *(uint4*)(sp + 192) = pack8(bb); *(uint4*)(sp + 256) = pack8(r); *(uint4*)(sp + 320) = pack8(v);
         *(uint4*)(p.gbuf + (size_t)gi * 512 + cb) = pack8(gg);
     }
+    __syncthreads();
+    }
 }
 
 DI void rope_item(const P& p, int idx, char* smem) {
-    const int tt0 = idx * 64, tid = threadIdx.x;
+    const int tt0 = idx * 64, tid = tidx();
     bf16_t* vtile = (bf16_t*)smem;
     __syncthreads();
 #pragma unroll 1
@@ -497,7 +508,7 @@
 }
 
 DI void phase2(const P& p, char* smem) {
-    for (int it = blockIdx.x; it < 128 + 512 + 8192; it += gridDim.x) {
+    for (int it = blockIdx.x; it < 128 + 512 + 1024; it += gridDim.x) {
         if (it < 128) {
             const int kv = it >> 6, bhk = (it >> 4) & 3, mt = (it >> 1) & 7, nt = it & 1, b = bhk >> 1, hk = bhk & 1;
             AFCmp af{p.proj + (size_t)(b * S_) * PLD + KVC + kv * 128 + hk * 64};
@@ -526,7 +537,7 @@
 }
 DI void scan_unit(const P& p, int su, char* smem) {
     const int xcd = su & 7, kq = su >> 3, bh = xcd * 2 + (kq >> 3), oct = kq & 7, b = bh >> 3, h = bh & 7;
-    const int tid = threadIdx.x, wave = tid >> 6, lane = tid & 63;
+    const int tid = tidx(), wave = tid >> 6, lane = tid & 63;
     float* buf = (float*)smem;
     float* ypb = (float*)(smem + 49152);
     const bf16_t* sbase = p.stream + (size_t)bh * S_ * 384;
@@ -606,30 +617,23 @@
     unsigned wunion[4 * 8];
     unsigned bunion[8];
     int unit;
+    int pad_[3];
+    uint4 q[4 * 4 * 64];
 };
 
-DI void attn_load(const bf16_t* kbase, int kstride, const bf16_t* vtbase, int vtstride, uint4 (&r)[4], int tid, bool needv) {
-#pragma unroll
-    for (int i = 0; i < 2; ++i) { const int c = tid + i * 256; r[i] = *(const uint4*)(kbase + (size_t)(c >> 3) * kstride + (c & 7) * 8); }
-    if (needv) {
-#pragma unroll
-        for (int i = 0; i < 2; ++i) { const int c = tid + i * 256; r[2 + i] = *(const uint4*)(vtbase + (size_t)(c >> 3) * vtstride + (c & 7) * 8); }
-    }
-}
-DI void attn_store(AttnSmem& sm, const uint4 (&r)[4], int tid, bool needv) {
-#pragma unroll
-    for (int i = 0; i < 2; ++i) { const int c = tid + i * 256; *(uint4*)&sm.k[(c >> 3) * 72 + (c & 7) * 8] = r[i]; }
-    if (needv) {
-#pragma unroll
-        for (int i = 0; i < 2; ++i) {
-            const int c = tid + i * 256; bf16_t* d = &sm.vt[(c >> 3) * 68 + (c & 7) * 8];
-            *(uint2*)d = make_uint2(r[2 + i].x, r[2 + i].y); *(uint2*)(d + 4) = make_uint2(r[2 + i].z, r[2 + i].w);
-        }
-    }
-}
+#define ATTN_LOAD(KBASE, KSTRIDE, VTBASE, VTSTRIDE, NEEDV) { \
+    rk0 = *(const uint4*)((KBASE) + (size_t)(tid >> 3) * (KSTRIDE) + (tid & 7) * 8); \
+    rk1 = *(const uint4*)((KBASE) + (size_t)((tid >> 3) + 32) * (KSTRIDE) + (tid & 7) * 8); \
+    if (NEEDV) { rv0 = *(const uint4*)((VTBASE) + (size_t)(tid >> 3) * (VTSTRIDE) + (tid & 7) * 8); \
+                 rv1 = *(const uint4*)((VTBASE) + (size_t)((tid >> 3) + 32) * (VTSTRIDE) + (tid & 7) * 8); } }
+#define ATTN_STORE(NEEDV) { \
+    *(uint4*)&sm.k[(tid >> 3) * 72 + (tid & 7) * 8] = rk0; *(uint4*)&sm.k[((tid >> 3) + 32) * 72 + (tid & 7) * 8] = rk1; \
+    if (NEEDV) { bf16_t* d0_ = &sm.vt[(tid >> 3) * 68 + (tid & 7) * 8]; bf16_t* d1_ = &sm.vt[((tid >> 3) + 32) * 68 + (tid & 7) * 8]; \
+        *(uint2*)d0_ = make_uint2(rv0.x, rv0.y); *(uint2*)(d0_ + 4) = make_uint2(rv0.z, rv0.w); \
+        *(uint2*)d1_ = make_uint2(rv1.x, rv1.y); *(uint2*)(d1_ + 4) = make_uint2(rv1.z, rv1.w); } }
 
 template <int MODE, bool EM>
-DI void attn_tile(AttnSmem& sm, const bf16x8 (&qf)[4], f32x16 (&o)[2], float& m, float& l, const float inv_l, const int lo, const int hi, const bool lane_on,
+DI void attn_tile(AttnSmem& sm, const uint4* qs, f32x16 (&o)[2], float& m, float& l, const float inv_l, const int lo, const int hi, const bool lane_on,
                   const int lane, const int tokl, const int jbase) {
     const int rr = lane & 31, hh = lane >> 5;
     f32x16 s[2];
@@ -640,7 +644,8 @@
 #pragma unroll
         for (int ks = 0; ks < 4; ++ks) {
             const bf16x8 kf = *(const bf16x8*)&sm.k[(mt * 32 + rr) * 72 + ks * 16 + hh * 8];
-            s[mt] = MFMA32(kf, qf[ks], s[mt]);
+            const bf16x8 qv = __builtin_bit_cast(bf16x8, qs[ks * 64]);
+            s[mt] = MFMA32(kf, qv, s[mt]);
         }
         asm volatile("" ::: "memory");
     }
@@ -735,16 +740,14 @@
 
 DI void attn_unit(const P& p, int u, char* smem) {
     AttnSmem& sm = *(AttnSmem*)smem;
-    const int tid = threadIdx.x, wave = tid >> 6, lane = tid & 63, rr = lane & 31, hh = lane >> 5;
+    const int tid = tidx(), wave = tid >> 6, lane = tid & 63, rr = lane & 31, hh = lane >> 5;
     const int tile = 511 - (u >> 2), bhk = u & 3, b = bhk >> 1, hk = bhk & 1, t0 = tile * 32;
     const int tokl = wave * 8 + (rr >> 2), t = t0 + tokl, g = rr & 3, head = hk * 4 + g;
     const size_t tokg = (size_t)b * S_ + t;
-    bf16x8 qf[4];
-#pragma unroll
-    for (int ks = 0; ks < 4; ++ks) qf[ks] = *(const bf16x8*)(p.proj + tokg * PLD + QC + head * 64 + ks * 16 + hh * 8);
-    float gate[3];
-#pragma unroll
-    for (int i = 0; i < 3; ++i) gate[i] = sigmoidf_(__uint_as_float((unsigned)p.proj[tokg * PLD + GC + head * 3 + i] << 16));
+    uint4* qs = &sm.q[wave * 256 + lane];
+#pragma unroll
+    for (int ks = 0; ks < 4; ++ks) qs[ks * 64] = *(const uint4*)(p.proj + tokg * PLD + QC + head * 64 + ks * 16 + hh * 8);
+#define GATE(i) sigmoidf_(__uint_as_float((unsigned)p.proj[((size_t)b * S_ + t) * PLD + GC + head * 3 + (i)] << 16))
 #pragma unroll
     for (int i = 0; i < 8; ++i) *(float4*)&sm.imp[(tid + i * 256) * 4] = make_float4(0.f, 0.f, 0.f, 0.f);
     sm.selbits[tid] = 0u;
@@ -754,7 +757,7 @@
 #pragma unroll
         for (int i = 0; i < 16; ++i) o[dt][i] = 0.f;
     float* park = &sm.imp[wave * 2048 + lane];
-    uint4 rg[4];
+    uint4 rk0, rk1, rv0 = make_uint4(0, 0, 0, 0), rv1 = make_uint4(0, 0, 0, 0);
     const int ntc = (t0 >> 10) + 1;
     const int vmaxi = (t >= 31) ? ((t - 31) >> 4) : -1;
     const int twmin = t0 + wave * 8;
@@ -762,26 +765,26 @@
     const bf16_t* kcb = p.kc + (size_t)bhk * 1024 * 64;
     const bf16_t* vcb = p.vcT + (size_t)bhk * 64 * 1024;
     float m = -1e30f, l = 0.f;
-    attn_load(kcb, 64, vcb, 1024, rg, tid, false);
+    ATTN_LOAD(kcb, 64, vcb, 1024, false)
     for (int j = 0; j < ntc; ++j) {
         __syncthreads();
-        attn_store(sm, rg, tid, false);
+        ATTN_STORE(false)
         __syncthreads();
-        if (j + 1 < ntc) attn_load(kcb + (size_t)(j + 1) * 64 * 64, 64, vcb, 1024, rg, tid, false);
-        if (j * 64 + 63 <= wvmin) attn_tile<0, false>(sm, qf, o, m, l, 0.f, 0, 0, true, lane, tokl, 0);
-        else attn_tile<0, true>(sm, qf, o, m, l, 0.f, 0, vmaxi - j * 64, true, lane, tokl, 0);
+        if (j + 1 < ntc) ATTN_LOAD(kcb + (size_t)(j + 1) * 64 * 64, 64, vcb, 1024, false)
+        if (j * 64 + 63 <= wvmin) attn_tile<0, false>(sm, qs, o, m, l, 0.f, 0, 0, true, lane, tokl, 0);
+        else attn_tile<0, true>(sm, qs, o, m, l, 0.f, 0, vmaxi - j * 64, true, lane, tokl, 0);
     }
     {
         const float lt = l + __shfl_xor(l, 32);
         const float inv_l = lt > 0.f ? 1.f / lt : 0.f;
-        attn_load(kcb, 64, vcb, 1024, rg, tid, true);
+        ATTN_LOAD(kcb, 64, vcb, 1024, true)
         for (int j = 0; j < ntc; ++j) {
             __syncthreads();
-            attn_store(sm, rg, tid, true);
+            ATTN_STORE(true)
             __syncthreads();
-            if (j + 1 < ntc) attn_load(kcb + (size_t)(j + 1) * 64 * 64, 64, vcb + (j + 1) * 64, 1024, rg, tid, true);
-            if (j * 64 + 63 <= wvmin) attn_tile<2, false>(sm, qf, o, m, l, inv_l, 0, 0, true, lane, tokl, j * 16);
-            else attn_tile<2, true>(sm, qf, o, m, l, inv_l, 0, vmaxi - j * 64, true, lane, tokl, j * 16);
+            if (j + 1 < ntc) ATTN_LOAD(kcb + (size_t)(j + 1) * 64 * 64, 64, vcb + (j + 1) * 64, 1024, true)
+            if (j * 64 + 63 <= wvmin) attn_tile<2, false>(sm, qs, o, m, l, inv_l, 0, 0, true, lane, tokl, j * 16);
+            else attn_tile<2, true>(sm, qs, o, m, l, inv_l, 0, vmaxi - j * 64, true, lane, tokl, j * 16);
         }
     }
     __syncthreads();
@@ -826,10 +829,13 @@
     __syncthreads();
     if (tid < 8) sm.bunion[tid] = sm.wunion[tid] | sm.wunion[8 + tid] | sm.wunion[16 + tid] | sm.wunion[24 + tid];
     __syncthreads();
-#pragma unroll
-    for (int dt = 0; dt < 2; ++dt)
-#pragma unroll
-        for (int i = 0; i < 16; ++i) { park[(dt * 16 + i) * 64] = gate[0] * o[dt][i]; o[dt][i] = 0.f; }
+    {
+        const float g0 = GATE(0);
+#pragma unroll
+        for (int dt = 0; dt < 2; ++dt)
+#pragma unroll
+            for (int i = 0; i < 16; ++i) { park[(dt * 16 + i) * 64] = g0 * o[dt][i]; o[dt][i] = 0.f; }
+    }
     {
         const bf16_t* kb = p.proj + (size_t)(b * S_) * PLD + KVC + 2 * 128 + hk * 64;
         const bf16_t* vb = p.vT + (size_t)((0 * 4 + bhk) * 64) * S_;
@@ -844,22 +850,22 @@
             return -1;
         };
         int j = nextj(-1);
-        if (j >= 0) attn_load(kb + (size_t)j * 64 * PLD, PLD, vb + j * 64, S_, rg, tid, true);
+        if (j >= 0) ATTN_LOAD(kb + (size_t)j * 64 * PLD, PLD, vb + j * 64, S_, true)
         while (j >= 0) {
             __syncthreads();
-            attn_store(sm, rg, tid, true);
+            ATTN_STORE(true)
             __syncthreads();
             const int jn = nextj(j);
-            if (jn >= 0) attn_load(kb + (size_t)jn * 64 * PLD, PLD, vb + jn * 64, S_, rg, tid, true);
+            if (jn >= 0) ATTN_LOAD(kb + (size_t)jn * 64 * PLD, PLD, vb + jn * 64, S_, true)
             if ((sm.wunion[wave * 8 + (j >> 5)] >> (j & 31)) & 1u) {
                 const bool selme = (sm.selbits[tokl * 8 + (j >> 5)] >> (j & 31)) & 1u;
-                if (j < cur) attn_tile<1, false>(sm, qf, o, m, l, 0.f, 0, 0, selme, lane, tokl, 0);
-                else attn_tile<1, true>(sm, qf, o, m, l, 0.f, 0, selme ? t - j * 64 : -1, true, lane, tokl, 0);
+                if (j < cur) attn_tile<1, false>(sm, qs, o, m, l, 0.f, 0, 0, selme, lane, tokl, 0);
+                else attn_tile<1, true>(sm, qs, o, m, l, 0.f, 0, selme ? t - j * 64 : -1, true, lane, tokl, 0);
             }
             j = jn;
         }
         const float lt = l + __shfl_xor(l, 32);
-        const float sc = lt > 0.f ? gate[1] / lt : 0.f;
+        const float sc = lt > 0.f ? GATE(1) / lt : 0.f;
 #pragma unroll
         for (int dt = 0; dt < 2; ++dt)
 #pragma unroll
@@ -870,17 +876,17 @@
         const bf16_t* vb = p.vT + (size_t)((1 * 4 + bhk) * 64) * S_;
         m = -1e30f; l = 0.f;
         const int jlo = (t0 >= 511) ? ((t0 - 511) >> 6) : 0, jhi = t0 >> 6;
-        attn_load(kb + (size_t)jlo * 64 * PLD, PLD, vb + jlo * 64, S_, rg, tid, true);
+        ATTN_LOAD(kb + (size_t)jlo * 64 * PLD, PLD, vb + jlo * 64, S_, true)
         for (int j = jlo; j <= jhi; ++j) {
             __syncthreads();
-            attn_store(sm, rg, tid, true);
+            ATTN_STORE(true)
             __syncthreads();
-            if (j + 1 <= jhi) attn_load(kb + (size_t)(j + 1) * 64 * PLD, PLD, vb + (j + 1) * 64, S_, rg, tid, true);
-            if (j * 64 >= twmin + 7 - 511 && j * 64 + 63 <= twmin) attn_tile<1, false>(sm, qf, o, m, l, 0.f, 0, 0, true, lane, tokl, 0);
-            else attn_tile<1, true>(sm, qf, o, m, l, 0.f, t - 511 - j * 64, t - j * 64, true, lane, tokl, 0);
+            if (j + 1 <= jhi) ATTN_LOAD(kb + (size_t)(j + 1) * 64 * PLD, PLD, vb + (j + 1) * 64, S_, true)
+            if (j * 64 >= twmin + 7 - 511 && j * 64 + 63 <= twmin) attn_tile<1, false>(sm, qs, o, m, l, 0.f, 0, 0, true, lane, tokl, 0);
+            else attn_tile<1, true>(sm, qs, o, m, l, 0.f, t - 511 - j * 64, t - j * 64, true, lane, tokl, 0);
         }
         const float lt = l + __shfl_xor(l, 32);
-        const float sc = lt > 0.f ? gate[2] / lt : 0.f;
+        const float sc = lt > 0.f ? GATE(2) / lt : 0.f;
 #pragma unroll
         for (int dt = 0; dt < 2; ++dt)
 #pragma unroll
@@ -901,7 +907,7 @@
     AttnSmem& sm = *(AttnSmem*)smem;
     while (true) {
         __syncthreads();
-        if (threadIdx.x == 0) sm.unit = (int)atomicAdd(p.counter, 1u);
+        if (tidx() == 0) sm.unit = (int)atomicAdd(p.counter, 1u);
         __syncthreads();
         const int u = sm.unit;
         if (u >= 2048) break;
@@ -910,7 +916,7 @@
 }
 
 DI void phase4b(const P& p) {
-    const int tid = threadIdx.x;
+    const int tid = tidx();
     for (int it = blockIdx.x; it < T_ / 4; it += gridDim.x) {
         const int gi = it * 4 + (tid >> 6), cgp = tid & 63, h = cgp >> 3, c8 = (cgp & 7) * 8, col = cgp * 8, b = gi >> 14, s = gi & (S_ - 1);
         const float4 y0 = *(const float4*)(p.yraw + (size_t)gi * 512 + col), y1 = *(const float4*)(p.yraw + (size_t)gi * 512 + col + 4);
@@ -956,7 +962,7 @@
 };
 
 DI void final_item(float* io, const float* g, int idx) {
-    const int row = idx * 4 + (threadIdx.x >> 6), lane = threadIdx.x & 63;
+    const int row = idx * 4 + (tidx() >> 6), lane = tidx() & 63;
     float4* sp = (float4*)(io + (size_t)row * 1024);
     float4 v[4]; float ss = 0.f;
 #pragma unroll
@@ -968,14 +974,29 @@
         const float4 gv = ((const float4*)g)[lane + 64 * i];
         sp[lane + 64 * i] = make_float4(v[i].x * rs * gv.x, v[i].y * rs * gv.y, v[i].z * rs * gv.z, v[i].w * rs * gv.w);
     }
+}
+
+DI bool gemm_order(const int round, const int NT, int& mt, int& nt) {
+    if (gridDim.x == 512) {
+        const int xcd = blockIdx.x & 7, lb = blockIdx.x >> 3;
+        const int q = round * 64 + lb;
+        if (q >= 32 * NT) return false;
+        mt = xcd * 32 + (q / (8 * NT)) * 8 + (q & 7);
+        nt = (q >> 3) % NT;
+        return true;
+    }
+    const int it = round * gridDim.x + blockIdx.x;
+    if (it >= 256 * NT) return false;
+    mt = it / NT; nt = it - mt * NT;
+    return true;
 }
 
 DI void run_phase(const P& p, int ph, char* smem) {
     switch (ph) {
     case 0: phase0(p, smem); break;
     case 1:
-        for (int it = blockIdx.x; it < 256 * 25; it += gridDim.x) {
-            const int mt = it / 25, nt = it - mt * 25;
+        for (int rd = 0;; ++rd) {
+            int mt, nt; if (!gemm_order(rd, 25, mt, nt)) break;
             gemm_tile(AFPlain{p.A, 1024}, p.WinT + (size_t)nt * 128 * 1024, 1024, mt * 128, nt * 128, EpiProj{p.proj}, smem);
         }
         break;
@@ -984,8 +1005,8 @@
     case 4: phase4(p, smem); break;
     case 5: phase4b(p); break;
     case 6:
-        for (int it = blockIdx.x; it < 256 * 8; it += gridDim.x) {
-            const int mt = it >> 3, nt = it & 7;
+        for (int rd = 0;; ++rd) {
+            int mt, nt; if (!gemm_order(rd, 8, mt, nt)) break;
             gemm_tile(AFPlain{p.A, 1024}, p.WoutT + (size_t)nt * 128 * 1024, 1024, mt * 128, nt * 128, EpiOut{p.out, p.x}, smem);
         }
         break;
@@ -993,14 +1014,14 @@
         for (int it = blockIdx.x; it < T_ / 4; it += gridDim.x) rms_item(p.out, p.norm_ffn, p.A, it);
         break;
     case 8:
-        for (int it = blockIdx.x; it < 256 * 44; it += gridDim.x) {
-            const int mt = it / 44, nt = it - mt * 44;
+        for (int rd = 0;; ++rd) {
+            int mt, nt; if (!gemm_order(rd, 44, mt, nt)) break;
             gemm_tile(AFPlain{p.A, 1024}, p.WguT + (size_t)nt * 128 * 1024, 1024, mt * 128, nt * 128, EpiFfn1{p.stream}, smem);
         }
         break;
     case 9:
-        for (int it = blockIdx.x; it < 256 * 8; it += gridDim.x) {
-            const int mt = it >> 3, nt = it & 7;
+        for (int rd = 0;; ++rd) {
+            int mt, nt; if (!gemm_order(rd, 8, mt, nt)) break;
             gemm_tile(AFPlain{p.stream, DFF}, p.WdnT + (size_t)nt * 128 * DFF, DFF, mt * 128, nt * 128, EpiFfn2{p.out}, smem);
         }
         break;
@@ -1010,7 +1031,7 @@
     }
 }
 constexpr int NPHASE = 11;
-constexpr int SMEM_BYTES = 65536;
+constexpr int SMEM_BYTES = 73728;
 
 
 #define XB_TMO      128
@@ -1030,7 +1051,7 @@
 struct XcdBarrier { unsigned* bar; unsigned x; volatile LAS unsigned* st; };
 DI XcdBarrier xcd_barrier_post(unsigned* bar, volatile LAS unsigned* st) {
     XcdBarrier b; b.bar = bar; b.x = xb_xcc_id(); b.st = st;
-    if (threadIdx.x == 0) (void)xb_add(&bar[XB_XCNT(b.x)], 1u);
+    if (tidx() == 0) (void)xb_add(&bar[XB_XCNT(b.x)], 1u);
     return b;
 }
 DI void xcd_barrier_complete(unsigned* bar, unsigned x, unsigned& nloc, unsigned& nx) {
@@ -1049,7 +1070,7 @@
 DI void xcd_barrier(const XcdBarrier& b) {
     asm volatile("s_waitcnt vmcnt(0)" ::: "memory");
     __syncthreads();
-    if (threadIdx.x == 0) {
+    if (tidx() == 0) {
         unsigned* bar = b.bar;
         __builtin_amdgcn_s_waitcnt(0);
         unsigned nloc = b.st[0], nx = b.st[1];
@@ -1080,7 +1101,7 @@
     __shared__ uint4 xb_words;
     cg::grid_group grid = cg::this_grid();
     if (p.x == nullptr) grid.sync();
-    if (threadIdx.x == 0) xb_words = make_uint4(0u, 0u, 0u, 0u);
+    if (tidx() == 0) xb_words = make_uint4(0u, 0u, 0u, 0u);
     __syncthreads();
     const XcdBarrier xb = xcd_barrier_post(p.bar, (volatile LAS unsigned*)&xb_words);
     run_phase(p, 0, smem); xcd_barrier(xb);
```

Measured after the change: 3.474 ms. 2.3% less time.
